# Kernel tuning notes

Measured on AMD Instinct MI355X. Metric: run time of the kernel, lower is better.

## Reference

```python
"""Hybrid autoregressive decoder trunk: DEPTH post-norm (DeepNorm) layers.
Each layer has two sub-layers, both modulated by the per-sequence conditioning
vector c through adaLN shift / scale / gate.
  1. Token mixing with parallel head groups. One combined input projection is
     split by columns into four head groups:
       gated short convolution | RWKV-7 time mixing |
       sliding-window GQA with attention sinks and T5 relative bias |
       S5 complex-diagonal state space.
     The four group outputs are concatenated and pass through one output projection.
  2. Hierarchical mixture of gated-MLP experts: top-1 expert group, then top-2
     experts within that group.
Residual update per sub-layer: x <- LayerNorm(ALPHA * x + (1 + gate(c)) * sublayer(x)).
Inputs:  x (BATCH, SEQ, D_MODEL) float32, c (BATCH, D_MODEL) float32, plus weights.
Output:  (BATCH, SEQ, D_MODEL).
"""
import math
import jax
import jax.numpy as jnp
from jax import lax
import numpy as np

D_MODEL = 2048
BATCH = 2
SEQ = 8192
DEPTH = 2

F32 = jnp.float32
HEAD_DIM = 64
GROUP_WIDTH = D_MODEL // 4
D_MIX = 4 * GROUP_WIDTH
CONV_WIDTH = 3
RWKV_HEADS = GROUP_WIDTH // HEAD_DIM
RWKV_DECAY_RANK = 96
RWKV_A_RANK = 96
RWKV_GATE_RANK = 128
RWKV_GN_EPS = 64e-5
ATT_HEADS = GROUP_WIDTH // HEAD_DIM
ATT_KV_HEADS = max(1, ATT_HEADS // 4)
WINDOW = 128
ATT_BLOCK = 128
N_BUCKETS = 32
NEG_INF = -1e30
S5_CH = 16
S5_GROUPS = GROUP_WIDTH // S5_CH
S5_STATE = 64
N_EXPERT_GROUPS = 4
EXPERTS_PER_GROUP = 8
N_EXPERTS = N_EXPERT_GROUPS * EXPERTS_PER_GROUP
TOP_K = 2
D_EXPERT = D_MODEL // 4
MOE_BLOCK = 128
ALPHA = (2 * DEPTH) ** 0.25
BETA = (8 * DEPTH) ** -0.25
LN_EPS = 1e-5
RW_OFF = 3 * GROUP_WIDTH
RW_COLS = 3 * GROUP_WIDTH + RWKV_DECAY_RANK + RWKV_A_RANK + RWKV_GATE_RANK
ATT_OFF = RW_OFF + RW_COLS
ATT_Q = ATT_HEADS * HEAD_DIM
ATT_KV = ATT_KV_HEADS * HEAD_DIM
S5_OFF = ATT_OFF + ATT_Q + 2 * ATT_KV
N_IN = S5_OFF + GROUP_WIDTH


def layer_norm(x, gain=None, bias=None, eps=LN_EPS):
    x32 = x.astype(F32)
    mean = jnp.mean(x32, axis=-1, keepdims=True)
    var = jnp.mean(jnp.square(x32 - mean), axis=-1, keepdims=True)
    y = (x32 - mean) * lax.rsqrt(var + eps)
    if gain is not None:
        y = y * gain.astype(F32) + bias.astype(F32)
    return y


def ada_input(x, shift, scale):
    return (layer_norm(x) * (1.0 + scale[:, None, :]) + shift[:, None, :]).astype(x.dtype)


def short_conv_mixer(b_gate, c_gate, h, conv_w):
    z = c_gate * h
    z = lax.conv_general_dilated(z, conv_w[:, None, :].astype(z.dtype), window_strides=(1,),
                                 padding=[(CONV_WIDTH - 1, 0)],
                                 dimension_numbers=('NWC', 'WIO', 'NWC'),
                                 feature_group_count=z.shape[-1])
    return b_gate * z


def wkv7_scan(r, decay, k, v, a_vec, b_vec):
    Bsz, _, H, N = r.shape

    def step(state, inp):
        r_t, w_t, k_t, v_t, a_t, b_t = inp
        sa = jnp.einsum('bhvk,bhk->bhv', state, a_t)
        state = (state * w_t[:, :, None, :] + v_t[..., :, None] * k_t[..., None, :]
                 + sa[..., :, None] * b_t[..., None, :])
        return state, jnp.einsum('bhvk,bhk->bhv', state, r_t)

    xs = tuple(jnp.swapaxes(t, 0, 1) for t in (r, decay, k, v, a_vec, b_vec))
    _, ys = lax.scan(step, jnp.zeros((Bsz, H, N, N), F32), xs)
    return jnp.swapaxes(ys, 0, 1)


def rwkv7_mixer(cols, mu, w0, w2, a0, a2, g2, k_k, k_a, r_k, gn_g, gn_b):
    Bsz, S, _ = cols.shape
    G = GROUP_WIDTH
    p = cols.astype(F32)
    p_prev = jnp.pad(p, ((0, 0), (1, 0), (0, 0)))[:, :-1]
    p = p + (p_prev - p) * mu.astype(F32)
    r, k, v = p[..., :G], p[..., G:2 * G], p[..., 2 * G:3 * G]
    o = 3 * G
    w_lo = p[..., o:o + RWKV_DECAY_RANK]
    o += RWKV_DECAY_RANK
    a_lo = p[..., o:o + RWKV_A_RANK]
    o += RWKV_A_RANK
    g_lo = p[..., o:o + RWKV_GATE_RANK]
    w = -jax.nn.softplus(-(w0 + jnp.tanh(w_lo) @ w2)) - 0.5
    decay = jnp.exp(-jnp.exp(w))
    a = jax.nn.sigmoid(a0 + a_lo @ a2)
    g = jax.nn.sigmoid(g_lo) @ g2

    def heads(t):
        return t.reshape(Bsz, S, RWKV_HEADS, HEAD_DIM)

    kk = heads(k * k_k)
    kk = kk / jnp.maximum(jnp.sqrt(jnp.sum(kk * kk, axis=-1, keepdims=True)), 1e-12)
    k = k * (1.0 + (a - 1.0) * k_a)
    rh, kh, vh = heads(r), heads(k), heads(v)
    y = wkv7_scan(rh, heads(decay), kh, vh, -kk, kk * heads(a))
    mean = jnp.mean(y, axis=-1, keepdims=True)
    var = jnp.mean(jnp.square(y - mean), axis=-1, keepdims=True)
    y = ((y - mean) * lax.rsqrt(var + RWKV_GN_EPS)).reshape(Bsz, S, G) * gn_g + gn_b
    bonus = jnp.sum(rh * kh * r_k, axis=-1, keepdims=True) * vh
    return (y + bonus.reshape(Bsz, S, G)) * g


def t5_bucket(rel):
    n = jnp.maximum(rel, 0)
    max_exact = N_BUCKETS // 2
    n_f = jnp.maximum(n, 1).astype(F32)
    large = max_exact + (jnp.log(n_f / max_exact) / math.log(WINDOW / max_exact)
                         * (N_BUCKETS - max_exact)).astype(jnp.int32)
    return jnp.where(n < max_exact, n, jnp.minimum(large, N_BUCKETS - 1))


def swa_sink_attention(q, k, v, sinks, rel_bias):
    Bsz, S, _ = q.shape
    nb = S // ATT_BLOCK
    rep = ATT_HEADS // ATT_KV_HEADS
    qb = q.astype(F32).reshape(Bsz, nb, ATT_BLOCK, ATT_KV_HEADS, rep, HEAD_DIM)

    def with_prev(t):
        t = t.astype(F32).reshape(Bsz, nb, ATT_BLOCK, ATT_KV_HEADS, HEAD_DIM)
        prev = jnp.concatenate([jnp.zeros_like(t[:, :1]), t[:, :-1]], axis=1)
        return jnp.concatenate([prev, t], axis=2)

    kw, vw = with_prev(k), with_prev(v)
    scores = jnp.einsum('bnqgrd,bnkgd->bngrqk', qb, kw) * (HEAD_DIM ** -0.5)
    qi = jnp.arange(ATT_BLOCK)[:, None]
    kj = jnp.arange(2 * ATT_BLOCK)[None, :]
    rel = qi + ATT_BLOCK - kj
    bias = rel_bias.astype(F32)[t5_bucket(rel)]
    bias = jnp.transpose(bias, (2, 0, 1)).reshape(ATT_KV_HEADS, rep, ATT_BLOCK, 2 * ATT_BLOCK)
    key_pos = jnp.arange(nb)[:, None] * ATT_BLOCK + kj - ATT_BLOCK
    valid = ((rel >= 0) & (rel < WINDOW))[None] & (key_pos >= 0)[:, None, :]
    scores = jnp.where(valid[None, :, None, None], scores + bias, NEG_INF)
    sink = jnp.broadcast_to(sinks.astype(F32).reshape(1, 1, ATT_KV_HEADS, rep, 1, 1),
                            scores.shape[:-1] + (1,))
    probs = jax.nn.softmax(jnp.concatenate([scores, sink], axis=-1), axis=-1)[..., :-1]
    out = jnp.einsum('bngrqk,bnkgd->bnqgrd', probs, vw)
    return out.reshape(Bsz, S, ATT_Q)


def s5_mixer(u, lam_re, lam_im, log_dt, b_re, b_im, c_re, c_im, d_skip, glu_w, glu_b):
    Bsz, S, _ = u.shape
    u32 = u.astype(F32).reshape(Bsz, S, S5_GROUPS, S5_CH)
    lr, li = lam_re.astype(F32), lam_im.astype(F32)
    delta = jnp.exp(log_dt.astype(F32))[:, None]
    mag = jnp.exp(lr * delta)
    ab_re, ab_im = mag * jnp.cos(li * delta), mag * jnp.sin(li * delta)
    den = lr * lr + li * li
    z_re = ((ab_re - 1.0) * lr + ab_im * li) / den
    z_im = (ab_im * lr - (ab_re - 1.0) * li) / den
    br, bi = b_re.astype(F32), b_im.astype(F32)
    bb_re = z_re[..., None] * br - z_im[..., None] * bi
    bb_im = z_re[..., None] * bi + z_im[..., None] * br
    bu_re = jnp.einsum('gpc,bsgc->bsgp', bb_re, u32)
    bu_im = jnp.einsum('gpc,bsgc->bsgp', bb_im, u32)
    a_re = jnp.broadcast_to(ab_re, (1, S) + ab_re.shape)
    a_im = jnp.broadcast_to(ab_im, (1, S) + ab_im.shape)

    def combine(e1, e2):
        a1r, a1i, b1r, b1i = e1
        a2r, a2i, b2r, b2i = e2
        return (a2r * a1r - a2i * a1i, a2r * a1i + a2i * a1r,
                a2r * b1r - a2i * b1i + b2r, a2r * b1i + a2i * b1r + b2i)

    _, _, xr, xi = lax.associative_scan(combine, (a_re, a_im, bu_re, bu_im), axis=1)
    y = (jnp.einsum('gcp,bsgp->bsgc', c_re.astype(F32), xr)
         - jnp.einsum('gcp,bsgp->bsgc', c_im.astype(F32), xi)
         + d_skip.astype(F32) * u32)
    y = jax.nn.gelu(y.reshape(Bsz, S, GROUP_WIDTH))
    return y * jax.nn.sigmoid(y @ glu_w.astype(F32) + glu_b.astype(F32))


def hierarchical_moe(h, wg, bg, we, be, w1, w3, w2):
    Bsz, S, D = h.shape
    T = Bsz * S
    ht = h.reshape(T, D)
    h32 = ht.astype(F32)
    g_probs = jax.nn.softmax(h32 @ wg.astype(F32) + bg.astype(F32), axis=-1)
    g_val, g_idx = lax.top_k(g_probs, 1)
    e_logits = (h32 @ we.astype(F32) + be.astype(F32)).reshape(T, N_EXPERT_GROUPS, EXPERTS_PER_GROUP)
    e_logits = jnp.take_along_axis(e_logits, g_idx[:, :, None], axis=1)[:, 0]
    e_val, e_idx = lax.top_k(e_logits, TOP_K)
    weights = jax.nn.softmax(e_val, axis=-1) * g_val
    expert_id = g_idx * EXPERTS_PER_GROUP + e_idx
    n_assign = T * TOP_K
    n_rows = ((n_assign + N_EXPERTS * (MOE_BLOCK - 1) + MOE_BLOCK - 1) // MOE_BLOCK) * MOE_BLOCK
    n_blocks = n_rows // MOE_BLOCK
    flat_e = expert_id.reshape(n_assign)
    flat_tok = jnp.repeat(jnp.arange(T, dtype=jnp.int32), TOP_K)
    order = jnp.argsort(flat_e)
    se, stok, sw = flat_e[order], flat_tok[order], weights.reshape(n_assign)[order]
    counts = jnp.bincount(flat_e, length=N_EXPERTS)
    padded = ((counts + MOE_BLOCK - 1) // MOE_BLOCK) * MOE_BLOCK
    pad_end = jnp.cumsum(padded)
    pad_start = pad_end - padded
    raw_start = jnp.cumsum(counts) - counts
    dest = pad_start[se] + (jnp.arange(n_assign) - raw_start[se])
    row_tok = jnp.zeros((n_rows,), jnp.int32).at[dest].set(stok)
    block_expert = jnp.minimum(
        jnp.searchsorted(pad_end, jnp.arange(n_blocks) * MOE_BLOCK, side='right'), N_EXPERTS - 1)
    xb = ht[row_tok].reshape(n_blocks, MOE_BLOCK, D)

    def expert_block(args):
        xblk, e = args
        return (jax.nn.silu(xblk @ w1[e]) * (xblk @ w3[e])) @ w2[e]

    yr = lax.map(expert_block, (xb, block_expert)).reshape(n_rows, D)
    ya = yr[dest].astype(F32) * sw[:, None]
    return jax.ops.segment_sum(ya, stok, num_segments=T).reshape(Bsz, S, D)


def setup_inputs(seed: int = 0) -> dict:
    key = jax.random.key(seed)
    keys = jax.random.split(key, 48)
    counter = [0]

    def nxt():
        k = keys[counter[0]]
        counter[0] += 1
        return k

    def nrm(shape, scale):
        return jax.random.normal(nxt(), shape, F32) * scale

    def unif(shape, lo, hi):
        return jax.random.uniform(nxt(), shape, F32, lo, hi)

    L, D, G = DEPTH, D_MODEL, GROUP_WIDTH
    col_scale = np.ones((N_IN,), np.float32)
    col_scale[RW_OFF + 2 * G:RW_OFF + 3 * G] = BETA
    col_scale[ATT_OFF + ATT_Q + ATT_KV:ATT_OFF + ATT_Q + 2 * ATT_KV] = BETA
    return {
        'x': nrm((BATCH, SEQ, D), 1.0),
        'c': nrm((BATCH, D), 1.0),
        'w_ada': nrm((L, D, 6 * D), 0.2 * D ** -0.5),
        'b_ada': nrm((L, 6 * D), 0.02),
        'ln_g': 1.0 + nrm((L, 2, D), 0.02),
        'ln_b': nrm((L, 2, D), 0.02),
        'w_in': nrm((L, D, N_IN), D ** -0.5) * jnp.asarray(col_scale),
        'w_out': nrm((L, D_MIX, D), BETA * D_MIX ** -0.5),
        'conv_w': nrm((L, CONV_WIDTH, G), CONV_WIDTH ** -0.5),
        'rwkv_mu': unif((L, RW_COLS), 0.0, 1.0),
        'rwkv_w0': jnp.linspace(-6.0, -1.0, G, dtype=F32)[None] + nrm((L, G), 0.1),
        'rwkv_w2': nrm((L, RWKV_DECAY_RANK, G), 0.1 * RWKV_DECAY_RANK ** -0.5),
        'rwkv_a0': nrm((L, G), 0.1),
        'rwkv_a2': nrm((L, RWKV_A_RANK, G), 0.5 * RWKV_A_RANK ** -0.5),
        'rwkv_g2': nrm((L, RWKV_GATE_RANK, G), RWKV_GATE_RANK ** -0.5),
        'rwkv_kk': 0.85 + nrm((L, G), 0.02),
        'rwkv_ka': 1.0 + nrm((L, G), 0.02),
        'rwkv_rk': -0.04 + nrm((L, RWKV_HEADS, HEAD_DIM), 0.02),
        'rwkv_gn_g': 1.0 + nrm((L, G), 0.02),
        'rwkv_gn_b': nrm((L, G), 0.02),
        'attn_sinks': nrm((L, ATT_HEADS), 0.5),
        'rel_bias': nrm((N_BUCKETS, ATT_HEADS), 0.5),
        's5_lambda_re': -0.5 + nrm((L, S5_GROUPS, S5_STATE), 0.01),
        's5_lambda_im': math.pi * jnp.arange(S5_STATE, dtype=F32)[None, None] + nrm((L, S5_GROUPS, S5_STATE), 0.01),
        's5_log_dt': unif((L, S5_GROUPS), math.log(1e-3), math.log(1e-1)),
        's5_b_re': nrm((L, S5_GROUPS, S5_STATE, S5_CH), (2 * S5_CH) ** -0.5),
        's5_b_im': nrm((L, S5_GROUPS, S5_STATE, S5_CH), (2 * S5_CH) ** -0.5),
        's5_c_re': nrm((L, S5_GROUPS, S5_CH, S5_STATE), S5_STATE ** -0.5),
        's5_c_im': nrm((L, S5_GROUPS, S5_CH, S5_STATE), S5_STATE ** -0.5),
        's5_d': nrm((L, S5_GROUPS, S5_CH), 0.5),
        's5_glu_w': nrm((L, G, G), G ** -0.5),
        's5_glu_b': nrm((L, G), 0.02),
        'router_group_w': nrm((L, D, N_EXPERT_GROUPS), D ** -0.5),
        'router_group_b': nrm((L, N_EXPERT_GROUPS), 0.01),
        'router_expert_w': nrm((L, D, N_EXPERTS), D ** -0.5),
        'router_expert_b': nrm((L, N_EXPERTS), 0.01),
        'moe_w1': nrm((L, N_EXPERTS, D, D_EXPERT), BETA * D ** -0.5),
        'moe_w3': nrm((L, N_EXPERTS, D, D_EXPERT), BETA * D ** -0.5),
        'moe_w2': nrm((L, N_EXPERTS, D_EXPERT, D), BETA * D_EXPERT ** -0.5),
    }


def reference(x, c, w_ada, b_ada, ln_g, ln_b, w_in, w_out, conv_w, rwkv_mu, rwkv_w0, rwkv_w2,
              rwkv_a0, rwkv_a2, rwkv_g2, rwkv_kk, rwkv_ka, rwkv_rk, rwkv_gn_g, rwkv_gn_b,
              attn_sinks, rel_bias, s5_lambda_re, s5_lambda_im, s5_log_dt, s5_b_re, s5_b_im,
              s5_c_re, s5_c_im, s5_d, s5_glu_w, s5_glu_b, router_group_w, router_group_b,
              router_expert_w, router_expert_b, moe_w1, moe_w3, moe_w2):
    dt = x.dtype
    G = GROUP_WIDTH
    for l in range(DEPTH):
        mod = (jax.nn.silu(c) @ w_ada[l] + b_ada[l]).astype(F32)
        sh1, sc1, gt1, sh2, sc2, gt2 = jnp.split(mod, 6, axis=-1)
        h = ada_input(x, sh1, sc1)
        p = h @ w_in[l]
        y_conv = short_conv_mixer(p[..., 0:G], p[..., G:2 * G], p[..., 2 * G:3 * G], conv_w[l])
        y_rwkv = rwkv7_mixer(p[..., RW_OFF:ATT_OFF], rwkv_mu[l], rwkv_w0[l], rwkv_w2[l],
                             rwkv_a0[l], rwkv_a2[l], rwkv_g2[l], rwkv_kk[l], rwkv_ka[l],
                             rwkv_rk[l], rwkv_gn_g[l], rwkv_gn_b[l])
        y_att = swa_sink_attention(p[..., ATT_OFF:ATT_OFF + ATT_Q],
                                   p[..., ATT_OFF + ATT_Q:ATT_OFF + ATT_Q + ATT_KV],
                                   p[..., ATT_OFF + ATT_Q + ATT_KV:S5_OFF],
                                   attn_sinks[l], rel_bias)
        y_ssm = s5_mixer(p[..., S5_OFF:N_IN], s5_lambda_re[l], s5_lambda_im[l], s5_log_dt[l],
                         s5_b_re[l], s5_b_im[l], s5_c_re[l], s5_c_im[l], s5_d[l],
                         s5_glu_w[l], s5_glu_b[l])
        y_mix = jnp.concatenate([t.astype(dt) for t in (y_conv, y_rwkv, y_att, y_ssm)], axis=-1) @ w_out[l]
        x = layer_norm(ALPHA * x.astype(F32) + (1.0 + gt1)[:, None, :] * y_mix.astype(F32),
                       ln_g[l, 0], ln_b[l, 0]).astype(dt)
        h = ada_input(x, sh2, sc2)
        y_moe = hierarchical_moe(h, router_group_w[l], router_group_b[l], router_expert_w[l],
                                 router_expert_b[l], moe_w1[l], moe_w3[l], moe_w2[l])
        x = layer_norm(ALPHA * x.astype(F32) + (1.0 + gt2)[:, None, :] * y_moe.astype(F32),
                       ln_g[l, 1], ln_b[l, 1]).astype(dt)
    return x
```

## Files before the change

### kernel.hip

```cpp
#include <hip/hip_runtime.h>
#include <cstdio>
#include <cstdint>
namespace pg8 {
#define PG8_LAS __attribute__((address_space(3)))
typedef unsigned short bf16_t;
typedef short bf16x8 __attribute__((ext_vector_type(8)));
typedef float f32x4 __attribute__((ext_vector_type(4)));
typedef unsigned u32x4 __attribute__((ext_vector_type(4)));
constexpr int BM = 256, BK = 64, HALF = 128, HTB = HALF * BK * 2  , STAGE_BYTES = 8 * HTB, NXCD = 8, WGM = 8;

__host__ __device__ __forceinline__ int lds_byte(int r, int c) { const int st = (r >> 4) * 2 + (c >> 5), rr = r & 15, cc = c & 31, ob = rr * 64 + cc * 2; return st * 1024 + (ob ^ (((ob >> 9) & 1) << 5)); }
__host__ __device__ __forceinline__ void stage_rc(int b, int& R, int& C) { const int st = b / 1024, sb = b % 1024, swz = sb ^ (((sb >> 9) & 1) << 5); R = (st >> 1) * 16 + swz / 64; C = (st & 1) * 32 + (swz % 64) / 2; }
__host__ __device__ __forceinline__ int perm32(int rho) { const int n = rho >> 4, i = rho & 15; return 8 * (i >> 2) + 4 * n + (i & 3); }


struct Unit { int pm, pn, po; };
struct Gemm { const bf16_t* A; const bf16_t* Bt; int K; };

struct StaticOrder {
    int nM, nN, nwg, G, c;
    __device__ void init(int M, int N, int G_, int c_) { nM = M / BM; nN = N / BM; nwg = nM * nN; G = G_; c = c_; }
    __device__ bool next(int i, Unit& u) const {
        const long L = (long)i * G + c; if (L >= nwg) return false;
        int wgid = (int)L; { const int q = nwg / NXCD, r = nwg % NXCD, xcd = wgid % NXCD, off = wgid / NXCD; wgid = (xcd < r ? xcd * (q + 1) : r * (q + 1) + (xcd - r) * q) + off; }
        const int nig = WGM * nN, gid = wgid / nig, fm = gid * WGM, gsz = (nM - fm) < WGM ? (nM - fm) : WGM;
        u.pm = fm + ((wgid % nig) % gsz); u.pn = (wgid % nig) / gsz; u.po = u.pn; return true;
    }
    __device__ __forceinline__ void a_ready(const Unit&) const {}
    __device__ __forceinline__ void done(const Unit&) const {}
};
struct GroupedOrder {
    int ntiles, npn, G, c; const int* tile_e;
    __device__ bool next(int i, Unit& u) const {
        const int L = i * G + c; if (L >= ntiles * npn) return false;
        const int t = L / npn, pn = L % npn; u.pm = t; u.po = pn; u.pn = tile_e[t] * npn + pn; return true;
    }
    __device__ __forceinline__ void a_ready(const Unit&) const {}
    __device__ __forceinline__ void done(const Unit&) const {}
};
__device__ __forceinline__ unsigned cvt_pk_bf16(float lo, float hi) { unsigned r; asm volatile("s_nop 0\n\tv_cvt_pk_bf16_f32 %0, %1, %2" : "=v"(r) : "v"(lo), "v"(hi)); return r; }
template <class Epi, class Sched, bool ALIGN_EPI = false, bool SP2 = false>
__device__ __forceinline__ void gemm_phase(PG8_LAS unsigned char* lds, const Gemm g, const Sched& S, const Epi& E) {
    int tid_ = threadIdx.x; asm volatile("" : "+v"(tid_));
    const int tid = tid_, wid = __builtin_amdgcn_readfirstlane(tid >> 6), lane = tid & 63, wr = wid >> 2, wc = wid & 3, fr = lane & 15, fq = lane >> 4;
    const int K = g.K, nt = K / BK;
    unsigned voffA[2], voffB[2];
#pragma unroll
    for (int i = 0; i < 2; ++i) { int R, C; stage_rc(tid * 16 + i * 8192, R, C); const int Rb = Epi::PERM ? ((R & ~31) + perm32(R & 31)) : R;
        voffA[i] = (unsigned)(R * K + C) * 2u; voffB[i] = (unsigned)(Rb * K + C) * 2u; }
    const size_t kstep = (size_t)(BK * 2);
    const size_t hstep = (size_t)HALF * K * 2;
    const size_t tstep = 2 * hstep;
    const unsigned ldsw = (unsigned)wid * 1024u;
    const int aoff = lds_byte(wr * 64 + fr, fq * 8), boff = lds_byte(wc * 32 + fr, fq * 8);
#define PG8_SA(b, h) (((b) * 2 + (h)) * HTB)
#define PG8_SB(b, h) ((4 + (b) * 2 + (h)) * HTB)
#define PG8_STAGE(bufoff, gbase, voff) do { _Pragma("unroll") for (int _i = 0; _i < 2; ++_i) \
        __builtin_amdgcn_global_load_lds((const unsigned*)((const char*)(gbase) + (voff)[_i]), (PG8_LAS unsigned*)(lds + (bufoff) + ldsw + _i * 8192), 16, 0, 0); } while (0)
#define PG8_LDA(dst, b, h) do { _Pragma("unroll") for (int m = 0; m < 4; ++m) _Pragma("unroll") for (int k = 0; k < 2; ++k) dst[m][k] = *(const PG8_LAS bf16x8*)(lds + PG8_SA(b, h) + aoff + m * 2048 + k * 1024); } while (0)
#define PG8_LDB(dst, b, h) do { _Pragma("unroll") for (int n = 0; n < 2; ++n) _Pragma("unroll") for (int k = 0; k < 2; ++k) dst[n][k] = *(const PG8_LAS bf16x8*)(lds + PG8_SB(b, h) + boff + n * 2048 + k * 1024); } while (0)
#define PG8_MMA(ai, bj, At, Bt) do { __builtin_amdgcn_s_setprio(1); _Pragma("unroll") for (int m = 0; m < 4; ++m) _Pragma("unroll") for (int n = 0; n < 2; ++n) _Pragma("unroll") for (int k = 0; k < 2; ++k) \
        acc[ai][bj][m][n] = __builtin_amdgcn_mfma_f32_16x16x32_bf16(Bt[n][k], At[m][k], acc[ai][bj][m][n], 0, 0, 0); __builtin_amdgcn_s_setprio(0); } while (0)
#define PG8_WAIT_V(n) asm volatile("s_waitcnt vmcnt(" #n ")" ::: "memory")
#define PG8_WAIT_L(n) asm volatile("s_waitcnt lgkmcnt(" #n ")" ::: "memory")
#define PG8_BAR __builtin_amdgcn_s_barrier()
#define PG8_SCHED __builtin_amdgcn_sched_barrier(0)
    Unit cur, nxt; int ui = 0;
    if (!S.next(0, cur)) return;
    f32x4 acc[2][2][4][2];
#pragma unroll
    for (int a = 0; a < 2; ++a)
#pragma unroll
        for (int b = 0; b < 2; ++b)
#pragma unroll
            for (int m = 0; m < 4; ++m)
#pragma unroll
                for (int n = 0; n < 2; ++n) acc[a][b][m][n] = (f32x4){0.f, 0.f, 0.f, 0.f};
    bf16x8 At[4][2], B0[2][2], B1[2][2];
    const char* cA = (const char*)g.A + (size_t)cur.pm * tstep; const char* cB = (const char*)g.Bt + (size_t)cur.pn * tstep;
    S.a_ready(cur);
    if constexpr (SP2) {
        PG8_STAGE(PG8_SB(0, 0), cB, voffB); PG8_STAGE(PG8_SB(0, 1), cB + hstep, voffB); PG8_STAGE(PG8_SA(0, 0), cA, voffA); PG8_STAGE(PG8_SA(0, 1), cA + hstep, voffA);
        if (wr == 1) PG8_BAR;
        PG8_WAIT_V(2); PG8_BAR;
        PG8_STAGE(PG8_SB(1, 0), cB + kstep, voffB); PG8_STAGE(PG8_SA(1, 0), cA + kstep, voffA); PG8_STAGE(PG8_SB(1, 1), cB + hstep + kstep, voffB);
        PG8_WAIT_V(6); PG8_BAR;
    } else {
        PG8_STAGE(PG8_SB(0, 0), cB, voffB); PG8_STAGE(PG8_SA(0, 0), cA, voffA); PG8_STAGE(PG8_SB(0, 1), cB + hstep, voffB); PG8_STAGE(PG8_SA(0, 1), cA + hstep, voffA);
        if (wr == 1) PG8_BAR;
        PG8_WAIT_V(4); PG8_BAR;
        PG8_STAGE(PG8_SB(1, 0), cB + kstep, voffB); PG8_STAGE(PG8_SA(1, 0), cA + kstep, voffA); PG8_STAGE(PG8_SB(1, 1), cB + hstep + kstep, voffB);
        PG8_WAIT_V(6); PG8_BAR;
    }
    for (;;) {
        const bool has_next = S.next(ui + 1, nxt);
        const char* nA = has_next ? (const char*)g.A + (size_t)nxt.pm * tstep : cA; const char* nB = has_next ? (const char*)g.Bt + (size_t)nxt.pn * tstep : cB;
        for (int t = 0; t < nt; t += 2) {
            const bool last = (t == nt - 2);
            const char* a1 = cA + (size_t)(t + 1) * kstep;
            const char* a2 = last ? nA : cA + (size_t)(t + 2) * kstep; const char* b2 = last ? nB : cB + (size_t)(t + 2) * kstep;
            const char* a3 = a2 + kstep; const char* b3 = b2 + kstep;
            if (last && has_next) S.a_ready(nxt);
            if constexpr (SP2) {
            PG8_LDB(B0, 0, 0); PG8_LDB(B1, 0, 1); PG8_SCHED; PG8_LDA(At, 0, 0); PG8_STAGE(PG8_SA(1, 1), a1 + hstep, voffA);
            PG8_WAIT_V(8); PG8_WAIT_L(0); PG8_BAR; PG8_MMA(0, 0, At, B0); PG8_MMA(0, 1, At, B1); PG8_BAR; PG8_SCHED;
            PG8_LDA(At, 0, 1); PG8_STAGE(PG8_SB(0, 0), b2, voffB); PG8_STAGE(PG8_SB(0, 1), b2 + hstep, voffB); PG8_STAGE(PG8_SA(0, 0), a2, voffA);
            PG8_WAIT_V(8); PG8_WAIT_L(0); PG8_BAR; PG8_MMA(1, 0, At, B0); PG8_MMA(1, 1, At, B1); PG8_BAR; PG8_SCHED;
            PG8_LDB(B0, 1, 0); PG8_LDB(B1, 1, 1); PG8_SCHED; PG8_LDA(At, 1, 0); PG8_STAGE(PG8_SA(0, 1), a2 + hstep, voffA);
            PG8_WAIT_V(8); PG8_WAIT_L(0); PG8_BAR; PG8_MMA(0, 0, At, B0); PG8_MMA(0, 1, At, B1); PG8_BAR; PG8_SCHED;
            PG8_LDA(At, 1, 1); PG8_STAGE(PG8_SB(1, 0), b3, voffB); PG8_STAGE(PG8_SB(1, 1), b3 + hstep, voffB); PG8_STAGE(PG8_SA(1, 0), a3, voffA);
            PG8_WAIT_V(8); PG8_WAIT_L(0); PG8_BAR; PG8_MMA(1, 0, At, B0); PG8_MMA(1, 1, At, B1); PG8_BAR; PG8_SCHED;
            } else {
            PG8_LDB(B0, 0, 0); PG8_SCHED; PG8_LDA(At, 0, 0); PG8_STAGE(PG8_SA(1, 1), a1 + hstep, voffA);
            PG8_WAIT_L(8); PG8_BAR; PG8_WAIT_L(0); PG8_MMA(0, 0, At, B0); PG8_BAR; PG8_SCHED;
            PG8_LDB(B1, 0, 1); PG8_STAGE(PG8_SB(0, 0), b2, voffB);
            PG8_BAR; PG8_WAIT_L(0); PG8_MMA(0, 1, At, B1); PG8_BAR;
            PG8_LDA(At, 0, 1); PG8_STAGE(PG8_SA(0, 0), a2, voffA);
            PG8_BAR; PG8_WAIT_L(0); PG8_MMA(1, 0, At, B0); PG8_BAR; PG8_SCHED;
            PG8_STAGE(PG8_SB(0, 1), b2 + hstep, voffB);
            PG8_WAIT_V(6); PG8_BAR; PG8_MMA(1, 1, At, B1); PG8_BAR;
            PG8_LDB(B0, 1, 0); PG8_SCHED; PG8_LDA(At, 1, 0); PG8_STAGE(PG8_SA(0, 1), a2 + hstep, voffA);
            PG8_WAIT_L(8); PG8_BAR; PG8_WAIT_L(0); PG8_MMA(0, 0, At, B0); PG8_BAR; PG8_SCHED;
            PG8_LDB(B1, 1, 1); PG8_STAGE(PG8_SB(1, 0), b3, voffB);
            PG8_BAR; PG8_WAIT_L(0); PG8_MMA(0, 1, At, B1); PG8_BAR;
            PG8_LDA(At, 1, 1); PG8_STAGE(PG8_SA(1, 0), a3, voffA);
            PG8_BAR; PG8_WAIT_L(0); PG8_MMA(1, 0, At, B0); PG8_BAR; PG8_SCHED;
            PG8_STAGE(PG8_SB(1, 1), b3 + hstep, voffB);
            PG8_WAIT_V(6); PG8_BAR; PG8_MMA(1, 1, At, B1); PG8_BAR;
            }
        }
        if constexpr (ALIGN_EPI) { if (wr == 0) PG8_BAR; }
        if constexpr (!Epi::AFTER_DRAIN) { E(acc, cur, wr, wc, fr, fq); S.done(cur); }
        if (!has_next) break;
#pragma unroll
        for (int a = 0; a < 2; ++a)
#pragma unroll
            for (int b = 0; b < 2; ++b)
#pragma unroll
                for (int m = 0; m < 4; ++m)
#pragma unroll
                    for (int n = 0; n < 2; ++n) acc[a][b][m][n] = (f32x4){0.f, 0.f, 0.f, 0.f};
        cur = nxt; cA = nA; cB = nB; ++ui;
        if constexpr (ALIGN_EPI) { if (wr == 1) PG8_BAR; }
    }
    PG8_WAIT_V(0);
    if constexpr (!ALIGN_EPI) { if (wr == 0) PG8_BAR; }
    PG8_BAR;
    if constexpr (Epi::AFTER_DRAIN) { E.fused(acc, cur, wr, wc, fr, fq, lds, wid, lane); S.done(cur); }
#undef PG8_SA
#undef PG8_SB
#undef PG8_STAGE
#undef PG8_LDA
#undef PG8_LDB
#undef PG8_MMA
#undef PG8_WAIT_V
#undef PG8_WAIT_L
#undef PG8_BAR
#undef PG8_SCHED
}
}

constexpr int D = 2048, BATCH = 2, SEQ = 8192, T = BATCH * SEQ, DEPTH = 2, GW = 512;
constexpr int RW_OFF = 3 * GW, RW_COLS = 3 * GW + 96 + 96 + 128, ATT_OFF = RW_OFF + RW_COLS, S5_OFF = ATT_OFF + 512 + 256, NIN = S5_OFF + GW, NINP = 4864;
static_assert(NIN == 4672 && ATT_OFF == 3392 && S5_OFF == 4160, "column layout");
constexpr int NEXP = 32, DEXP = 512, MAXTILES = 160, MAXROWS = MAXTILES * 256;
constexpr float ALPHA = 1.41421356237f, LN_EPS = 1e-5f, GN_EPS = 64e-5f;
constexpr int NWAVES = 8, NT = 512;
constexpr int KS_MOD = 8;

constexpr size_t MiB = 1u << 20;
constexpr size_t WS_CTL = 0, CTL_ZERO_BYTES = 1 * MiB;
constexpr size_t WS_MODP = 1 * MiB;
constexpr size_t WS_MODF = 4 * MiB;
constexpr size_t WS_WIN = 5 * MiB;
constexpr size_t WS_WOUT = 24 * MiB;
constexpr size_t WS_GLU = 32 * MiB;
constexpr size_t WS_LORA = WS_GLU + MiB / 2;
constexpr size_t WS_ROUT = 33 * MiB;
constexpr size_t WS_S5C = WS_ROUT + MiB / 2;
constexpr size_t WS_MISC = 34 * MiB;
constexpr size_t WS_W13 = 36 * MiB;
constexpr size_t WS_W2 = 164 * MiB;
constexpr size_t WS_H = 228 * MiB;
constexpr size_t WS_Z = 292 * MiB;
constexpr size_t WS_P = 420 * MiB;
constexpr size_t WS_YCAT = 572 * MiB;
constexpr size_t WS_RW = 636 * MiB;
constexpr size_t WS_RWSC = 892 * MiB;
constexpr size_t WS_YS = 894 * MiB;
constexpr size_t WS_S5E = 910 * MiB;
constexpr size_t WS_S5X = 914 * MiB;
constexpr size_t WS_WIN2 = 918 * MiB;
constexpr size_t WS_LORA2 = 937 * MiB, WS_S5C2 = 938 * MiB;
constexpr size_t WS_CK = 939 * MiB;
constexpr size_t WS_END = 1164 * MiB;
constexpr size_t WS_XB = WS_P;
constexpr size_t WS_YR = WS_P;
constexpr size_t WS_HLO = WS_RW;
constexpr size_t WS_HMID = WS_RW + 64 * MiB;
static_assert(WS_P + (size_t)MAXROWS * 2048 * 2 <= WS_RW, "XB overlay");
constexpr size_t MI_COUNTS = 0;
constexpr size_t MI_TILEE = 64 * 1024;
constexpr size_t MI_ROUTE_E = 128 * 1024;
constexpr size_t MI_ROUTE_W = 256 * 1024;
constexpr size_t MI_DEST = 384 * 1024;
constexpr size_t MI_ROWW = 512 * 1024;
constexpr size_t S5C_LAM = 0;
constexpr size_t S5C_BB = 32 * 1024;
constexpr size_t S5C_CP = 32 * 1024 + 256 * 1024;
static_assert(S5C_CP + 32 * 16 * 128 * 2 <= MiB / 2, "S5C");
__device__ __forceinline__ constexpr size_t ws_win(int l) { return (l & 1) ? WS_WIN2 : WS_WIN; }
__device__ __forceinline__ constexpr size_t ws_lora(int l) { return (l & 1) ? WS_LORA2 : WS_LORA; }
__device__ __forceinline__ constexpr size_t ws_s5c(int l) { return (l & 1) ? WS_S5C2 : WS_S5C; }
constexpr int CW_BAR = 4096;

constexpr int RING_OFF = 0, RING_BYTES = 131072;
constexpr int XTRA_OFF = RING_BYTES;
constexpr int LDSCTL_OFF = XTRA_OFF + 16384, MISC_OFF = LDSCTL_OFF + 320;
constexpr int LDS_BYTES = LDSCTL_OFF + 1024;
static_assert(LDS_BYTES <= 163840, "LDS");

#define GAS __attribute__((address_space(1)))
#define LAS __attribute__((address_space(3)))
#define DI __device__ __forceinline__
typedef unsigned short bf16;
typedef unsigned v4u __attribute__((ext_vector_type(4)));
typedef unsigned v2u __attribute__((ext_vector_type(2)));
typedef float f32x4 __attribute__((ext_vector_type(4)));
typedef float f32x2 __attribute__((ext_vector_type(2)));
typedef int i32x2 __attribute__((ext_vector_type(2)));
typedef short bf16x8 __attribute__((ext_vector_type(8)));
typedef GAS unsigned gu32;
#define RLX_AGENT __ATOMIC_RELAXED, __HIP_MEMORY_SCOPE_AGENT
#define LDS_WAIT() asm volatile("s_waitcnt lgkmcnt(0)" ::: "memory")
#define VM_WAIT() asm volatile("s_waitcnt vmcnt(0)" ::: "memory")
using pg8::cvt_pk_bf16;
typedef __bf16 bf2_t __attribute__((ext_vector_type(2)));
DI unsigned cvt_pk_safe(float lo, float hi) { const bf2_t r = __builtin_convertvector((f32x2){lo, hi}, bf2_t); return __builtin_bit_cast(unsigned, r); }
DI float bf_lo(unsigned u) { return __builtin_bit_cast(float, u << 16); }
DI float bf_hi(unsigned u) { return __builtin_bit_cast(float, u & 0xffff0000u); }
DI float bf1(bf16 b) { return __builtin_bit_cast(float, (unsigned)b << 16); }
DI float rcpf_(float x) { return __builtin_amdgcn_rcpf(x); }
DI float sigmoidf_(float x) { return rcpf_(1.f + __expf(-x)); }
DI float siluf_(float x) { return x * rcpf_(1.f + __expf(-x)); }
DI float tanhf_(float x) { const float e = __expf(-2.f * fabsf(x)); const float t = (1.f - e) * rcpf_(1.f + e); return x < 0.f ? -t : t; }
DI float gelu_tanh(float x) { const float u = 0.7978845608028654f * (x + 0.044715f * x * x * x); return 0.5f * x * (1.f + tanhf_(u)); }
template <int CTRL> DI float dppf(float x) { return __builtin_bit_cast(float, __builtin_amdgcn_update_dpp(0, __builtin_bit_cast(int, x), CTRL, 0xF, 0xF, true)); }
DI float allsum16(float x) { x += dppf<0xB1>(x); x += dppf<0x4E>(x); x += dppf<0x141>(x); x += dppf<0x140>(x); return x; }
DI float rdlane(float x, int l) { return __builtin_bit_cast(float, __builtin_amdgcn_readlane(__builtin_bit_cast(int, x), l)); }
DI float wave_sum(float v) { v = allsum16(v); return (rdlane(v, 0) + rdlane(v, 16)) + (rdlane(v, 32) + rdlane(v, 48)); }
DI bf16x8 as_frag(v4u v) { return __builtin_bit_cast(bf16x8, v); }
#define MFMA16(a, b, c) __builtin_amdgcn_mfma_f32_16x16x32_bf16((a), (b), (c), 0, 0, 0)

#define XB_TMO      128
#define XB_XCNT(j)  (256  + 64 * (j))
#define XB_XSUB(j)  (1280 + 64 * (j))
#define XB_XGEN(j)  (2304 + 64 * (j))
#define XB_TOP      3328
#define XB_TOPGEN   3392
#define XCD_BAR_WORDS 3456
#define XB_SPIN_CAP (1u << 18)
__device__ __forceinline__ unsigned xb_ld(unsigned* p)              { return __hip_atomic_load(p, __ATOMIC_RELAXED, __HIP_MEMORY_SCOPE_AGENT); }
__device__ __forceinline__ unsigned xb_add(unsigned* p, unsigned v) { return __hip_atomic_fetch_add(p, v, __ATOMIC_RELAXED, __HIP_MEMORY_SCOPE_AGENT); }
__device__ __forceinline__ unsigned xb_xcc_id() { return (unsigned)__builtin_amdgcn_s_getreg((3 << 11) | 20) & 0xFu; }
#define XB_SPIN(cond, bar) do { unsigned _sp = 0; while (cond) { __builtin_amdgcn_s_sleep(1); \
    if ((++_sp & 255u) == 0u) { if (xb_ld(&(bar)[XB_TMO])) break; if (_sp > XB_SPIN_CAP) { atomicAdd(&(bar)[XB_TMO], 1u); break; } } } } while (0)
struct XcdBarrier { unsigned* bar; unsigned x; volatile LAS unsigned* st; };
__device__ __forceinline__ XcdBarrier xcd_barrier_post(unsigned* bar, volatile LAS unsigned* st) {
    XcdBarrier b; b.bar = bar; b.x = xb_xcc_id(); b.st = st;
    if (threadIdx.x == 0) (void)xb_add(&bar[XB_XCNT(b.x)], 1u);
    return b;
}
__device__ __forceinline__ void xcd_barrier_complete(unsigned* bar, unsigned x, unsigned& nloc, unsigned& nx) {
    const unsigned G = gridDim.x * gridDim.y * gridDim.z;
    unsigned sum, cnt, mine, sp = 0u;
    for (;;) {
        sum = 0u; cnt = 0u; mine = 0u;
#pragma unroll
        for (unsigned j = 0; j < 16; ++j) { const unsigned c = xb_ld(&bar[XB_XCNT(j)]); sum += c; cnt += (c > 0u) ? 1u : 0u; mine = (j == x) ? c : mine; }
        if (sum == G) break;
        __builtin_amdgcn_s_sleep(1);
        if ((++sp & 255u) == 0u) { if (xb_ld(&bar[XB_TMO])) break; if (sp > XB_SPIN_CAP) { atomicAdd(&bar[XB_TMO], 1u); break; } }
    }
    nloc = mine > 0u ? mine : 1u; nx = cnt > 0u ? cnt : 1u;
}
__device__ __forceinline__ void xcd_barrier(const XcdBarrier& b) {
    asm volatile("s_waitcnt vmcnt(0)" ::: "memory");
    __syncthreads();
    if (threadIdx.x == 0) {
        unsigned* bar = b.bar;
        __builtin_amdgcn_s_waitcnt(0);
        unsigned nloc = b.st[0], nx = b.st[1];
        if (nloc == 0u) { xcd_barrier_complete(bar, b.x, nloc, nx); b.st[0] = nloc; b.st[1] = nx; }
        const unsigned old = xb_add(&bar[XB_XSUB(b.x)], 1u);
        const unsigned gen = old / nloc;
        if (old + 1u == (gen + 1u) * nloc) {
            __builtin_amdgcn_fence(__ATOMIC_RELEASE, "agent");
            asm volatile("s_waitcnt vmcnt(0)" ::: "memory");
            const unsigned og = xb_add(&bar[XB_TOP], 1u);
            const unsigned tg = og / nx;
            if (og + 1u == (tg + 1u) * nx) xb_add(&bar[XB_TOPGEN], 1u);
            else XB_SPIN(xb_ld(&bar[XB_TOPGEN]) == tg, bar);
            __builtin_amdgcn_fence(__ATOMIC_ACQUIRE, "agent");
            xb_add(&bar[XB_XGEN(b.x)], 1u);
            asm volatile("s_waitcnt vmcnt(0)" ::: "memory");
        } else {
            XB_SPIN(xb_ld(&bar[XB_XGEN(b.x)]) == gen, bar);
            __builtin_amdgcn_fence(__ATOMIC_ACQUIRE, "agent");
            asm volatile("s_waitcnt vmcnt(0)" ::: "memory");
        }
    }
    __syncthreads();
}

struct Frame {
    LAS unsigned char* lds;
    int tid, lane, wave, G, blk;
};
struct Args { const float* in[39]; float* out; unsigned char* ws; int ph_lo, ph_hi; };
typedef const __attribute__((address_space(4))) Args* KArgs;
DI KArgs launder(KArgs p) { asm volatile("" : "+s"(p)); return p; }
enum { I_X = 0, I_C, I_WADA, I_BADA, I_LNG, I_LNB, I_WIN, I_WOUT, I_CONVW, I_MU, I_W0, I_W2, I_A0, I_A2, I_G2, I_KK, I_KA, I_RK, I_GNG, I_GNB,
       I_SINKS, I_RELB, I_LRE, I_LIM, I_LOGDT, I_BRE, I_BIM, I_CRE, I_CIM, I_S5D, I_GLUW, I_GLUB, I_RGW, I_RGB, I_REW, I_REB, I_MW1, I_MW3, I_MW2 };

DI Frame mkframe(LAS unsigned char* lds) {
    Frame F; int t = threadIdx.x; asm volatile("" : "+v"(t)); int g = gridDim.x, b = blockIdx.x; asm volatile("" : "+s"(g), "+s"(b));
    F.lds = lds; F.tid = t; F.lane = t & 63; F.wave = __builtin_amdgcn_readfirstlane(t >> 6); F.G = g; F.blk = b; return F;
}
DI float mod_val(KArgs A, int l, int b, int col) {
    const float* mp = (const float*)(A->ws + WS_MODP) + ((size_t)(l * KS_MOD) * 2 + b) * 12288 + col;
    float s = A->in[I_BADA][l * 12288 + col];
#pragma unroll
    for (int ks = 0; ks < KS_MOD; ++ks) s += mp[(size_t)ks * 2 * 12288];
    return s;
}
template <bool PARTIAL = false>
DI void stage_mod(KArgs A, LAS float* dst, int l, int which, float add, int tid) {
    const float* mf = (const float*)(A->ws + WS_MODF) + (size_t)l * 2 * 12288 + which * 2048;
    for (int i = tid; i < 2 * 2048; i += NT) { const int b = i >> 11, c = i & 2047; dst[i] = add + (PARTIAL ? mod_val(A, l, b, which * 2048 + c) : mf[b * 12288 + c]); }
}
DI void mod_finalize(KArgs A, const Frame& F, int l) {
    float* mf = (float*)(A->ws + WS_MODF) + (size_t)l * 2 * 12288;
    for (int i = F.blk * NT + F.tid; i < 2 * 12288; i += F.G * NT) { const int b = i / 12288, c = i % 12288; mf[i] = mod_val(A, l, b, c); }
}
constexpr int TSCR = 64 * 65 * 4;
DI void transpose_item(const float* W, int K, int N, bf16* WT, int k0, int n0, int drow0, LAS float* scr, int lane) {
    f32x4 r[16]; const int rs = lane >> 4, cj = 4 * (lane & 15);
#pragma unroll
    for (int i = 0; i < 16; ++i) r[i] = *(const GAS f32x4*)(W + (size_t)(k0 + 4 * i + rs) * N + n0 + cj);
#pragma unroll
    for (int i = 0; i < 16; ++i) { LAS float* d = scr + (4 * i + rs) * 65 + cj; d[0] = r[i].x; d[1] = r[i].y; d[2] = r[i].z; d[3] = r[i].w; }
    LDS_WAIT(); asm volatile("" ::: "memory");
    const int c = lane & 7;
#pragma unroll
    for (int j = 0; j < 8; ++j) { const int n = (lane >> 3) + 8 * j; const LAS float* q = scr + (8 * c) * 65 + n;
        v4u o; o.x = cvt_pk_bf16(q[0 * 65], q[1 * 65]); o.y = cvt_pk_bf16(q[2 * 65], q[3 * 65]); o.z = cvt_pk_bf16(q[4 * 65], q[5 * 65]); o.w = cvt_pk_bf16(q[6 * 65], q[7 * 65]);
        *(GAS v4u*)(WT + (size_t)(drow0 + n) * K + k0 + 8 * c) = o; }
    LDS_WAIT(); asm volatile("" ::: "memory");
}
DI void phase_wprep_a(KArgs A, const Frame& F, int l, int wid, int nw, int parts = 3) {
    LAS float* scr = (LAS float*)(F.lds + RING_OFF + F.wave * TSCR);
    const int gw = wid, NGW = nw;
    if (parts & 1) { const float* W = A->in[I_WIN] + (size_t)l * D * NIN; bf16* WT = (bf16*)(A->ws + ws_win(l));
      constexpr int NB = NIN / 64, ITEMS = (D / 64) * NB;
      for (int it = gw; it < ITEMS; it += NGW) { const int kb = it / NB, nb = it % NB; transpose_item(W, D, NIN, WT, 64 * kb, 64 * nb, 64 * nb, scr, F.lane); }
      for (int i = gw * 64 + F.lane; i < (NINP - NIN) * D / 8; i += NGW * 64) *(GAS v4u*)(WT + (size_t)NIN * D + (size_t)i * 8) = (v4u){0u, 0u, 0u, 0u};
    }
    if (!(parts & 2)) return;
    const int gt = wid * 64 + F.lane, NGT = nw * 64;
    { bf16* L0 = (bf16*)(A->ws + ws_lora(l)); bf16* L1 = L0 + 512 * 96; bf16* L2 = L1 + 512 * 96;
      const float* w2 = A->in[I_W2] + (size_t)l * 96 * 512; const float* a2 = A->in[I_A2] + (size_t)l * 96 * 512; const float* g2 = A->in[I_G2] + (size_t)l * 128 * 512;
      for (int i = gt; i < 512 * 96; i += NGT) { const int n = i / 96, k = i % 96; L0[i] = (bf16)(cvt_pk_bf16(w2[k * 512 + n], 0.f) & 0xffffu); L1[i] = (bf16)(cvt_pk_bf16(a2[k * 512 + n], 0.f) & 0xffffu); }
      for (int i = gt; i < 512 * 128; i += NGT) { const int n = i / 128, k = i % 128; L2[i] = (bf16)(cvt_pk_bf16(g2[k * 512 + n], 0.f) & 0xffffu); }
    }
    { unsigned char* sc = A->ws + ws_s5c(l);
      for (int i = gt; i < 32 * 64; i += NGT) { const int g = i >> 6;
          const float lr = A->in[I_LRE][l * 2048 + i], li = A->in[I_LIM][l * 2048 + i], dt = expf(A->in[I_LOGDT][l * 32 + g]);
          const float mag = expf(lr * dt), ar = mag * cosf(li * dt), ai = mag * sinf(li * dt);
          float pr = ar, pi = ai;
#pragma unroll
          for (int s = 0; s < 6; ++s) { const float nr = pr * pr - pi * pi, ni = 2.f * pr * pi; pr = nr; pi = ni; }
          ((f32x4*)(sc + S5C_LAM))[i] = (f32x4){ar, ai, pr, pi};
          const float den = lr * lr + li * li, zr = ((ar - 1.f) * lr + ai * li) / den, zi = (ai * lr - (ar - 1.f) * li) / den;
          float* bb = (float*)(sc + S5C_BB) + (size_t)i * 32;
          const float* br = A->in[I_BRE] + ((size_t)l * 2048 + i) * 16; const float* bi = A->in[I_BIM] + ((size_t)l * 2048 + i) * 16;
#pragma unroll
          for (int c = 0; c < 16; ++c) { bb[c] = zr * br[c] - zi * bi[c]; bb[16 + c] = zr * bi[c] + zi * br[c]; } }
      bf16* cp = (bf16*)(sc + S5C_CP);
      for (int i = gt; i < 32 * 16 * 128; i += NGT) { const int k = i & 127, gc = i >> 7, p = k >> 1;
          const float v = (k & 1) ? -A->in[I_CIM][((size_t)l * 512 + gc) * 64 + p] : A->in[I_CRE][((size_t)l * 512 + gc) * 64 + p];
          cp[i] = (bf16)(cvt_pk_bf16(v, 0.f) & 0xffffu); }
    }
    {
        constexpr int NCG = 12288 / 256, ITEMS = NCG * KS_MOD, ROWS = D / KS_MOD;
        for (int it = gw; it < ITEMS; it += NGW) {
            const int ll = l, r = it, cg = r / KS_MOD, ks = r % KS_MOD, col = cg * 256 + 4 * F.lane;
            const float* wp = A->in[I_WADA] + ((size_t)ll * D + ks * ROWS) * 12288 + col; const float* cv = A->in[I_C] + ks * ROWS;
            f32x4 a0 = {0.f, 0.f, 0.f, 0.f}, a1 = {0.f, 0.f, 0.f, 0.f};
#pragma unroll 8
            for (int k = 0; k < ROWS; ++k) { const f32x4 w = *(const GAS f32x4*)(wp + (size_t)k * 12288); const float s0 = siluf_(cv[k]), s1 = siluf_(cv[D + k]); a0 += w * s0; a1 += w * s1; }
            float* mp = (float*)(A->ws + WS_MODP) + ((size_t)(ll * KS_MOD + ks) * 2) * 12288 + col;
            *(GAS f32x4*)mp = a0; *(GAS f32x4*)(mp + 12288) = a1;
        }
    }
}
DI void phase_wprep_b(KArgs A, const Frame& F, int l, int gw, int NGW) {
    LAS float* scr = (LAS float*)(F.lds + RING_OFF + F.wave * TSCR);
    constexpr int IT_O = (D / 64) * (D / 64), IT_G = (512 / 64) * (512 / 64), IT_13 = (D / 64) * (DEXP / 64), IT_2 = (DEXP / 64) * (D / 64);
    constexpr int TOTAL = IT_O + IT_G + NEXP * (2 * IT_13 + IT_2);
    for (int it = gw; it < TOTAL; it += NGW) {
        int r = it;
        if (r < IT_O) { const int nbk = D / 64, kb = r / nbk, nb = r % nbk; transpose_item(A->in[I_WOUT] + (size_t)l * D * D, D, D, (bf16*)(A->ws + WS_WOUT), 64 * kb, 64 * nb, 64 * nb, scr, F.lane); continue; } r -= IT_O;
        if (r < IT_G) { const int nbk = 512 / 64, kb = r / nbk, nb = r % nbk; transpose_item(A->in[I_GLUW] + (size_t)l * 512 * 512, 512, 512, (bf16*)(A->ws + WS_GLU), 64 * kb, 64 * nb, 64 * nb, scr, F.lane); continue; } r -= IT_G;
        const int e = r / (2 * IT_13 + IT_2); r %= (2 * IT_13 + IT_2);
        if (r < 2 * IT_13) { const int which = r / IT_13, rr = r % IT_13, nbk = DEXP / 64, kb = rr / nbk, nb = rr % nbk, n0 = 64 * nb;
            const float* W = A->in[which ? I_MW3 : I_MW1] + ((size_t)l * NEXP + e) * D * DEXP;
            const int drow0 = e * 1024 + (n0 >> 7) * 256 + which * 128 + (n0 & 127);
            transpose_item(W, D, DEXP, (bf16*)(A->ws + WS_W13), 64 * kb, n0, drow0, scr, F.lane); continue; }
        r -= 2 * IT_13;
        { const int nbk = D / 64, kb = r / nbk, nb = r % nbk; const float* W = A->in[I_MW2] + ((size_t)l * NEXP + e) * DEXP * D;
          transpose_item(W, DEXP, D, (bf16*)(A->ws + WS_W2), 64 * kb, 64 * nb, e * 2048 + 64 * nb, scr, F.lane); }
    }
    { bf16* hi = (bf16*)(A->ws + WS_ROUT); bf16* lo = hi + 48 * 2048;
      for (int i = gw * 64 + F.lane; i < 48 * 2048; i += NGW * 64) { const int j = i >> 11, k = i & 2047;
          float w = 0.f; if (j < 4) w = A->in[I_RGW][((size_t)l * D + k) * 4 + j]; else if (j < 36) w = A->in[I_REW][((size_t)l * D + k) * 32 + (j - 4)];
          const unsigned h = cvt_pk_bf16(w, 0.f) & 0xffffu; const float wl = w - bf_lo(h);
          hi[i] = (bf16)h; lo[i] = (bf16)(cvt_pk_bf16(wl, 0.f) & 0xffffu); } }
}

DI void row_stats(const f32x4 (&v)[8], float& mean, float& rstd) {
    float s = 0.f;
#pragma unroll
    for (int j = 0; j < 8; ++j) s += (v[j].x + v[j].y) + (v[j].z + v[j].w);
    mean = wave_sum(s) * (1.f / D); float s2 = 0.f;
#pragma unroll
    for (int j = 0; j < 8; ++j) { const f32x4 d = v[j] - mean; s2 += (d.x * d.x + d.y * d.y) + (d.z * d.z + d.w * d.w); }
    rstd = 1.f / sqrtf(wave_sum(s2) * (1.f / D) + LN_EPS);
}
DI void ada_store(const f32x4 (&v)[8], const LAS float* sc1p, const LAS float* sh, bf16* hrow, bf16* lorow, int lane) {
    float mean, rstd; row_stats(v, mean, rstd);
#pragma unroll
    for (int j = 0; j < 8; ++j) { const int c = 4 * (lane + 64 * j);
        const f32x4 a = *(const LAS f32x4*)(sc1p + c), b = *(const LAS f32x4*)(sh + c);
        const f32x4 h = (v[j] - mean) * rstd * a + b;
        v2u o; o.x = cvt_pk_bf16(h.x, h.y); o.y = cvt_pk_bf16(h.z, h.w);
        *(GAS v2u*)(hrow + c) = o;
        if (lorow) { v2u q; q.x = cvt_pk_bf16(h.x - bf_lo(o.x), h.y - bf_hi(o.x)); q.y = cvt_pk_bf16(h.z - bf_lo(o.y), h.w - bf_hi(o.y)); *(GAS v2u*)(lorow + c) = q; } }
}
DI void phase_ln_in(KArgs A, const Frame& F, int l) {
    LAS float* ms = (LAS float*)(F.lds + RING_OFF);
    stage_mod<true>(A, ms + 4096, l, 0, 0.f, F.tid); stage_mod<true>(A, ms, l, 1, 1.f, F.tid);
    mod_finalize(A, F, l);
    __syncthreads();
    const int gw = F.blk * NWAVES + F.wave, NGW = F.G * NWAVES;
    const float* x = A->in[I_X]; bf16* H = (bf16*)(A->ws + WS_H);
    for (int row0 = gw; row0 < T; row0 += 2 * NGW) { f32x4 v[2][8];
#pragma unroll
        for (int r = 0; r < 2; ++r) { const GAS f32x4* xr = (const GAS f32x4*)(x + (size_t)(row0 + r * NGW) * D) + F.lane;
#pragma unroll
            for (int j = 0; j < 8; ++j) v[r][j] = xr[64 * j]; }
#pragma unroll
        for (int r = 0; r < 2; ++r) { const int row = row0 + r * NGW, b = row >> 13; ada_store(v[r], ms + b * 2048, ms + 4096 + b * 2048, H + (size_t)row * D, nullptr, F.lane); } }
    __syncthreads();
}

struct EpiP {
    static constexpr bool PERM = true, AFTER_DRAIN = false;
    bf16* O; int ldc;
    DI void operator()(const f32x4 (&acc)[2][2][4][2], const pg8::Unit& u, int wr, int wc, int fr, int fq) const {
        const int row0 = u.pm * 256 + wr * 64 + fr, col0 = u.po * 256 + wc * 32 + 8 * fq;
#pragma unroll
        for (int ai = 0; ai < 2; ++ai)
#pragma unroll
            for (int m = 0; m < 4; ++m) { bf16* rowp = O + (size_t)(row0 + ai * 128 + m * 16) * ldc + col0;
#pragma unroll
                for (int bj = 0; bj < 2; ++bj) { const f32x4 v0 = acc[ai][bj][m][0], v1 = acc[ai][bj][m][1];
                    v4u w; w.x = cvt_pk_bf16(v0[0], v0[1]); w.y = cvt_pk_bf16(v0[2], v0[3]); w.z = cvt_pk_bf16(v1[0], v1[1]); w.w = cvt_pk_bf16(v1[2], v1[3]);
                    *(GAS v4u*)(rowp + bj * 128) = w; } }
    }
};
struct EpiGlu {
    static constexpr bool PERM = true, AFTER_DRAIN = false;
    const bf16* YS; bf16* O; const float* bias;
    DI void operator()(const f32x4 (&acc)[2][2][4][2], const pg8::Unit& u, int wr, int wc, int fr, int fq) const {
        const int row0 = u.pm * 256 + wr * 64 + fr, col0 = u.po * 256 + wc * 32 + 8 * fq;
#pragma unroll
        for (int ai = 0; ai < 2; ++ai)
#pragma unroll
            for (int m = 0; m < 4; ++m) { const int row = row0 + ai * 128 + m * 16;
#pragma unroll
                for (int bj = 0; bj < 2; ++bj) { const int col = col0 + bj * 128;
                    const v4u y = *(const GAS v4u*)(YS + (size_t)row * 512 + col);
                    const f32x4 b0 = *(const GAS f32x4*)(bias + col), b1 = *(const GAS f32x4*)(bias + col + 4);
                    const f32x4 v0 = acc[ai][bj][m][0] + b0, v1 = acc[ai][bj][m][1] + b1;
                    v4u w;
                    w.x = cvt_pk_bf16(bf_lo(y.x) * sigmoidf_(v0[0]), bf_hi(y.x) * sigmoidf_(v0[1]));
                    w.y = cvt_pk_bf16(bf_lo(y.y) * sigmoidf_(v0[2]), bf_hi(y.y) * sigmoidf_(v0[3]));
                    w.z = cvt_pk_bf16(bf_lo(y.z) * sigmoidf_(v1[0]), bf_hi(y.z) * sigmoidf_(v1[1]));
                    w.w = cvt_pk_bf16(bf_lo(y.w) * sigmoidf_(v1[2]), bf_hi(y.w) * sigmoidf_(v1[3]));
                    *(GAS v4u*)(O + (size_t)row * D + 1536 + col) = w; } }
    }
};
struct EpiZ {
    static constexpr bool PERM = false, AFTER_DRAIN = false;
    const float* X; float* Z; const LAS float* g1p;
    DI void operator()(const f32x4 (&acc)[2][2][4][2], const pg8::Unit& u, int wr, int wc, int fr, int fq) const {
        const int row0 = u.pm * 256 + wr * 64 + fr, col0 = u.po * 256 + wc * 32 + 4 * fq; const int b = (u.pm * 256) >> 13;
        f32x4 gv[2][2];
#pragma unroll
        for (int bj = 0; bj < 2; ++bj)
#pragma unroll
            for (int n = 0; n < 2; ++n) gv[bj][n] = *(const LAS f32x4*)(g1p + b * 2048 + col0 + bj * 128 + n * 16);
#pragma unroll
        for (int ai = 0; ai < 2; ++ai)
#pragma unroll
            for (int m = 0; m < 4; ++m) { const size_t ro = (size_t)(row0 + ai * 128 + m * 16) * D + col0;
#pragma unroll
                for (int bj = 0; bj < 2; ++bj)
#pragma unroll
                    for (int n = 0; n < 2; ++n) { const f32x4 xv = *(const GAS f32x4*)(X + ro + bj * 128 + n * 16);
                        *(GAS f32x4*)(Z + ro + bj * 128 + n * 16) = xv * ALPHA + gv[bj][n] * acc[ai][bj][m][n]; } }
    }
};
struct EpiMoeA {
    static constexpr bool PERM = true, AFTER_DRAIN = false;
    bf16* O;
    DI void operator()(const f32x4 (&acc)[2][2][4][2], const pg8::Unit& u, int wr, int wc, int fr, int fq) const {
        const int row0 = u.pm * 256 + wr * 64 + fr, col0 = u.po * 128 + wc * 32 + 8 * fq;
#pragma unroll
        for (int ai = 0; ai < 2; ++ai)
#pragma unroll
            for (int m = 0; m < 4; ++m) { const f32x4 a0 = acc[ai][0][m][0], a1 = acc[ai][0][m][1], b0 = acc[ai][1][m][0], b1 = acc[ai][1][m][1];
                v4u w; w.x = cvt_pk_bf16(siluf_(a0[0]) * b0[0], siluf_(a0[1]) * b0[1]); w.y = cvt_pk_bf16(siluf_(a0[2]) * b0[2], siluf_(a0[3]) * b0[3]);
                w.z = cvt_pk_bf16(siluf_(a1[0]) * b1[0], siluf_(a1[1]) * b1[1]); w.w = cvt_pk_bf16(siluf_(a1[2]) * b1[2], siluf_(a1[3]) * b1[3]);
                *(GAS v4u*)(O + (size_t)(row0 + ai * 128 + m * 16) * DEXP + col0) = w; }
    }
};
struct EpiMoeB {
    static constexpr bool PERM = true, AFTER_DRAIN = false;
    bf16* O; const float* roww;
    DI void operator()(const f32x4 (&acc)[2][2][4][2], const pg8::Unit& u, int wr, int wc, int fr, int fq) const {
        const int row0 = u.pm * 256 + wr * 64 + fr, col0 = u.po * 256 + wc * 32 + 8 * fq;
#pragma unroll
        for (int ai = 0; ai < 2; ++ai)
#pragma unroll
            for (int m = 0; m < 4; ++m) { const int row = row0 + ai * 128 + m * 16; const float s = roww[row]; bf16* rowp = O + (size_t)row * D + col0;
#pragma unroll
                for (int bj = 0; bj < 2; ++bj) { const f32x4 v0 = acc[ai][bj][m][0] * s, v1 = acc[ai][bj][m][1] * s;
                    v4u w; w.x = cvt_pk_bf16(v0[0], v0[1]); w.y = cvt_pk_bf16(v0[2], v0[3]); w.z = cvt_pk_bf16(v1[0], v1[1]); w.w = cvt_pk_bf16(v1[2], v1[3]);
                    *(GAS v4u*)(rowp + bj * 128) = w; } }
    }
};

DI void conv_part(KArgs A, const Frame& F, int l, int gw, int NGW) {
    const bf16* P = (const bf16*)(A->ws + WS_P); bf16* Y = (bf16*)(A->ws + WS_YCAT); const float* cw = A->in[I_CONVW] + (size_t)l * 3 * GW;
    for (int i = gw * 64 + F.lane; i < T * 64; i += NGW * 64) { const int t = i >> 6, c = (i & 63) * 8, ts = t & (SEQ - 1);
        const bf16* pr = P + (size_t)t * NINP + c;
        const v4u bg = *(const GAS v4u*)pr, c0 = *(const GAS v4u*)(pr + 512), h0 = *(const GAS v4u*)(pr + 1024);
        v4u c1 = {0u, 0u, 0u, 0u}, h1 = c1, c2 = c1, h2 = c1;
        if (ts >= 1) { c1 = *(const GAS v4u*)(pr - NINP + 512); h1 = *(const GAS v4u*)(pr - NINP + 1024); }
        if (ts >= 2) { c2 = *(const GAS v4u*)(pr - 2 * NINP + 512); h2 = *(const GAS v4u*)(pr - 2 * NINP + 1024); }
        const unsigned bgv[4] = {bg.x, bg.y, bg.z, bg.w}, c0v[4] = {c0.x, c0.y, c0.z, c0.w}, h0v[4] = {h0.x, h0.y, h0.z, h0.w}, c1v[4] = {c1.x, c1.y, c1.z, c1.w},
                       h1v[4] = {h1.x, h1.y, h1.z, h1.w}, c2v[4] = {c2.x, c2.y, c2.z, c2.w}, h2v[4] = {h2.x, h2.y, h2.z, h2.w};
        unsigned o[4];
#pragma unroll
        for (int k = 0; k < 4; ++k) {
            const float w0a = cw[c + 2 * k], w1a = cw[GW + c + 2 * k], w2a = cw[2 * GW + c + 2 * k], w0b = cw[c + 2 * k + 1], w1b = cw[GW + c + 2 * k + 1], w2b = cw[2 * GW + c + 2 * k + 1];
            const float ya = bf_lo(bgv[k]) * (w0a * bf_lo(c2v[k]) * bf_lo(h2v[k]) + w1a * bf_lo(c1v[k]) * bf_lo(h1v[k]) + w2a * bf_lo(c0v[k]) * bf_lo(h0v[k]));
            const float yb = bf_hi(bgv[k]) * (w0b * bf_hi(c2v[k]) * bf_hi(h2v[k]) + w1b * bf_hi(c1v[k]) * bf_hi(h1v[k]) + w2b * bf_hi(c0v[k]) * bf_hi(h0v[k]));
            o[k] = cvt_pk_bf16(ya, yb); }
        *(GAS v4u*)(Y + (size_t)t * D + c) = (v4u){o[0], o[1], o[2], o[3]}; }
}

constexpr int AK_PITCH = 144, AV_PITCH = 528;
constexpr int ATT_K_OFF = 0, ATT_V_OFF = 256 * AK_PITCH, ATT_B_OFF = ATT_V_OFF + 64 * AV_PITCH;
DI void attn_part(KArgs A, const Frame& F, int l, int blk0, int nblk, int item0, int item1) {
    const bf16* P = (const bf16*)(A->ws + WS_P); bf16* Y = (bf16*)(A->ws + WS_YCAT);
    LAS unsigned char* Ks = F.lds + RING_OFF + ATT_K_OFF; LAS unsigned char* Vs = F.lds + RING_OFF + ATT_V_OFF; LAS float* Bs = (LAS float*)(F.lds + RING_OFF + ATT_B_OFF);
    const int lane = F.lane, fr = lane & 15, fq = lane >> 4, w = F.wave;
    for (int item = item0 + (F.blk - blk0); item < item1; item += nblk) {
        const int b = item >> 7, g = (item >> 6) & 1, n = item & 63;
        const int tok0 = b * SEQ + 128 * (n - 1);
        for (int id = F.tid; id < 2048; id += NT) { const int key = id & 255, part = id >> 8; const bool ok = (n > 0) || (key >= 128);
            v4u kv = {0u, 0u, 0u, 0u}, vv = {0u, 0u, 0u, 0u};
            if (ok) { const bf16* src = P + (size_t)(tok0 + key) * NINP + ATT_OFF + 512 + 64 * g + 8 * part; kv = *(const GAS v4u*)src; vv = *(const GAS v4u*)(src + 128); }
            *(LAS v4u*)(Ks + key * AK_PITCH + 16 * part) = kv;
            LAS bf16* vd = (LAS bf16*)(Vs + (8 * part) * AV_PITCH) + key;
            vd[0 * (AV_PITCH / 2)] = (bf16)(vv.x & 0xffffu); vd[1 * (AV_PITCH / 2)] = (bf16)(vv.x >> 16); vd[2 * (AV_PITCH / 2)] = (bf16)(vv.y & 0xffffu); vd[3 * (AV_PITCH / 2)] = (bf16)(vv.y >> 16);
            vd[4 * (AV_PITCH / 2)] = (bf16)(vv.z & 0xffffu); vd[5 * (AV_PITCH / 2)] = (bf16)(vv.z >> 16); vd[6 * (AV_PITCH / 2)] = (bf16)(vv.w & 0xffffu); vd[7 * (AV_PITCH / 2)] = (bf16)(vv.w >> 16); }
        { const int r = F.tid >> 7, rel = F.tid & 127;
          int bucket = rel; if (rel >= 16) { bucket = 16 + (int)(logf((float)rel * (1.f / 16.f)) / logf(8.f) * 16.f); bucket = bucket < 31 ? bucket : 31; }
          Bs[r * 128 + rel] = A->in[I_RELB][bucket * 8 + 4 * g + r]; }
        __syncthreads();
        const int qi = 16 * w + fr, qtok = b * SEQ + 128 * n + qi;
#pragma unroll 1
        for (int r = 0; r < 4; ++r) { const int h = 4 * g + r;
            const bf16* qp = P + (size_t)qtok * NINP + ATT_OFF + 64 * h + 8 * fq;
            const bf16x8 q0 = as_frag(*(const GAS v4u*)qp), q1 = as_frag(*(const GAS v4u*)(qp + 32));
            const float sink = A->in[I_SINKS][l * 8 + h];
            f32x4 s[9]; float mx = sink;
#pragma unroll
            for (int kt = 0; kt < 9; ++kt) { const int nt = w + kt;
                const LAS unsigned char* kp = Ks + (16 * nt + fr) * AK_PITCH + 16 * fq;
                f32x4 acc = {0.f, 0.f, 0.f, 0.f};
                acc = MFMA16(as_frag(*(const LAS v4u*)kp), q0, acc); acc = MFMA16(as_frag(*(const LAS v4u*)(kp + 64)), q1, acc);
#pragma unroll
                for (int i = 0; i < 4; ++i) { const int j = 16 * nt + 4 * fq + i, rel = qi + 128 - j; const bool ok = (rel >= 0) && (rel < 128) && ((n > 0) || (j >= 128));
                    const float sc = ok ? acc[i] * 0.125f + Bs[r * 128 + (rel & 127)] : -1e30f; acc[i] = sc; mx = fmaxf(mx, sc); }
                s[kt] = acc; }
            mx = fmaxf(mx, __shfl_xor(mx, 16)); mx = fmaxf(mx, __shfl_xor(mx, 32));
            float den = 0.f;
#pragma unroll
            for (int kt = 0; kt < 9; ++kt)
#pragma unroll
                for (int i = 0; i < 4; ++i) { const float p = s[kt][i] > -1e29f ? __expf(s[kt][i] - mx) : 0.f; s[kt][i] = p; den += p; }
            den += __shfl_xor(den, 16); den += __shfl_xor(den, 32); den += __expf(sink - mx);
            const float inv = 1.f / den;
            f32x4 o[4];
#pragma unroll
            for (int dt = 0; dt < 4; ++dt) o[dt] = (f32x4){0.f, 0.f, 0.f, 0.f};
#pragma unroll
            for (int sp = 0; sp < 5; ++sp) { const int k0 = 2 * sp, k1 = 2 * sp + 1;
                v4u pf; pf.x = cvt_pk_bf16(s[k0][0], s[k0][1]); pf.y = cvt_pk_bf16(s[k0][2], s[k0][3]);
                if (k1 < 9) { pf.z = cvt_pk_bf16(s[k1 < 9 ? k1 : 8][0], s[k1 < 9 ? k1 : 8][1]); pf.w = cvt_pk_bf16(s[k1 < 9 ? k1 : 8][2], s[k1 < 9 ? k1 : 8][3]); } else { pf.z = 0u; pf.w = 0u; }
                int t0 = w + k0, t1 = w + k1; t1 = t1 < 16 ? t1 : 15;
#pragma unroll
                for (int dt = 0; dt < 4; ++dt) { const LAS unsigned char* vp = Vs + (16 * dt + fr) * AV_PITCH + 8 * fq;
                    const v2u va = *(const LAS v2u*)(vp + 32 * t0), vb = *(const LAS v2u*)(vp + 32 * t1);
                    o[dt] = MFMA16(as_frag((v4u){va.x, va.y, vb.x, vb.y}), as_frag(pf), o[dt]); } }
            bf16* op = Y + (size_t)qtok * D + 1024 + 64 * h + 4 * fq;
#pragma unroll
            for (int dt = 0; dt < 4; ++dt) { v2u ov; ov.x = cvt_pk_bf16(o[dt][0] * inv, o[dt][1] * inv); ov.y = cvt_pk_bf16(o[dt][2] * inv, o[dt][3] * inv); *(GAS v2u*)(op + 16 * dt) = ov; }
        }
        __syncthreads();
    }
}

DI void lerp8(const bf16* cur, const bf16* prv, bool has_prev, const float* mu, float (&o)[8]) {
    const v4u a = *(const GAS v4u*)cur; v4u b = {0u, 0u, 0u, 0u}; if (has_prev) b = *(const GAS v4u*)prv;
    const f32x4 m0 = *(const GAS f32x4*)mu, m1 = *(const GAS f32x4*)(mu + 4);
    const float av[8] = {bf_lo(a.x), bf_hi(a.x), bf_lo(a.y), bf_hi(a.y), bf_lo(a.z), bf_hi(a.z), bf_lo(a.w), bf_hi(a.w)};
    const float bv[8] = {bf_lo(b.x), bf_hi(b.x), bf_lo(b.y), bf_hi(b.y), bf_lo(b.z), bf_hi(b.z), bf_lo(b.w), bf_hi(b.w)};
    const float mv[8] = {m0.x, m0.y, m0.z, m0.w, m1.x, m1.y, m1.z, m1.w};
#pragma unroll
    for (int i = 0; i < 8; ++i) o[i] = av[i] + (bv[i] - av[i]) * mv[i];
}
DI void lerp4(const bf16* cur, const bf16* prv, bool has_prev, const float* mu, float (&o)[4]) {
    const v2u a = *(const GAS v2u*)cur; v2u b = {0u, 0u}; if (has_prev) b = *(const GAS v2u*)prv;
    const f32x4 m0 = *(const GAS f32x4*)mu;
    o[0] = bf_lo(a.x) + (bf_lo(b.x) - bf_lo(a.x)) * m0.x; o[1] = bf_hi(a.x) + (bf_hi(b.x) - bf_hi(a.x)) * m0.y;
    o[2] = bf_lo(a.y) + (bf_lo(b.y) - bf_lo(a.y)) * m0.z; o[3] = bf_hi(a.y) + (bf_hi(b.y) - bf_hi(a.y)) * m0.w;
}
constexpr size_t RWB = (size_t)T * GW;
constexpr int RP_L0 = 0, RP_L1 = 64 * 208, RP_L2 = 2 * 64 * 208, RP_PRM = RP_L2 + 64 * 272, RP_MUL = RP_PRM + 2048, RP_END = RP_MUL + 1280;
DI void rwkv_prep_part(KArgs A, const Frame& F, int l, int blk0, int nblk) {
    const bf16* P = (const bf16*)(A->ws + WS_P); float* RW = (float*)(A->ws + WS_RW); f32x4* SC = (f32x4*)(A->ws + WS_RWSC);
    const bf16* L0 = (const bf16*)(A->ws + ws_lora(l)); const bf16* L1 = L0 + 512 * 96; const bf16* L2 = L1 + 512 * 96;
    const float* mu = A->in[I_MU] + (size_t)l * RW_COLS;
    const int lane = F.lane, fr = lane & 15, fq = lane >> 4, h = (F.blk - blk0) & 7;
    LAS unsigned char* lb = F.lds + RING_OFF;
    for (int i = F.tid; i < 64 * 12; i += NT) { const int r = i / 12, p = i % 12;
        *(LAS v4u*)(lb + RP_L0 + r * 208 + 16 * p) = *(const GAS v4u*)(L0 + (size_t)(64 * h + r) * 96 + 8 * p); *(LAS v4u*)(lb + RP_L1 + r * 208 + 16 * p) = *(const GAS v4u*)(L1 + (size_t)(64 * h + r) * 96 + 8 * p); }
    for (int i = F.tid; i < 64 * 16; i += NT) { const int r = i >> 4, p = i & 15; *(LAS v4u*)(lb + RP_L2 + r * 272 + 16 * p) = *(const GAS v4u*)(L2 + (size_t)(64 * h + r) * 128 + 8 * p); }
    { LAS float* prm = (LAS float*)(lb + RP_PRM);
      if (F.tid < 64) { const int c = 64 * h + F.tid; prm[F.tid] = A->in[I_W0][l * GW + c]; prm[64 + F.tid] = A->in[I_A0][l * GW + c]; prm[128 + F.tid] = A->in[I_KK][l * GW + c]; prm[192 + F.tid] = A->in[I_KA][l * GW + c];
          prm[256 + F.tid] = A->in[I_RK][l * GW + c]; prm[320 + F.tid] = mu[c]; prm[384 + F.tid] = mu[512 + c]; prm[448 + F.tid] = mu[1024 + c]; }
      if (F.tid >= 128 && F.tid < 128 + 320) ((LAS float*)(lb + RP_MUL))[F.tid - 128] = mu[1536 + F.tid - 128]; }
    __syncthreads();
    const LAS float* prm = (const LAS float*)(lb + RP_PRM); const LAS float* mul = (const LAS float*)(lb + RP_MUL);
#pragma unroll 1
    for (int j = 0; j < 4; ++j) {
        const int tg = ((F.blk - blk0) >> 3) + 32 * (F.wave + 8 * j), t = tg * 16 + fr; const bool hp = (t & (SEQ - 1)) != 0;
        const bf16* pc = P + (size_t)t * NINP + RW_OFF; const bf16* pp = pc - NINP;
        v4u la[10], lp[10]; v2u xa[3][4], xb[3][4];
#pragma unroll
        for (int s2 = 0; s2 < 10; ++s2) { const int c = 1536 + 32 * s2 + 8 * fq; la[s2] = *(const GAS v4u*)(pc + c); lp[s2] = (v4u){0u, 0u, 0u, 0u}; if (hp) lp[s2] = *(const GAS v4u*)(pp + c); }
#pragma unroll
        for (int q = 0; q < 3; ++q)
#pragma unroll
            for (int nt = 0; nt < 4; ++nt) { const int c = 512 * q + 64 * h + 16 * nt + 4 * fq; xa[q][nt] = *(const GAS v2u*)(pc + c); xb[q][nt] = (v2u){0u, 0u}; if (hp) xb[q][nt] = *(const GAS v2u*)(pp + c); }
        bf16x8 fx[10];
#pragma unroll
        for (int s2 = 0; s2 < 10; ++s2) { const f32x4 m0 = *(const LAS f32x4*)(mul + 32 * s2 + 8 * fq), m1 = *(const LAS f32x4*)(mul + 32 * s2 + 8 * fq + 4);
            const v4u a = la[s2], b = lp[s2];
            float v[8] = {bf_lo(a.x), bf_hi(a.x), bf_lo(a.y), bf_hi(a.y), bf_lo(a.z), bf_hi(a.z), bf_lo(a.w), bf_hi(a.w)};
            const float bv[8] = {bf_lo(b.x), bf_hi(b.x), bf_lo(b.y), bf_hi(b.y), bf_lo(b.z), bf_hi(b.z), bf_lo(b.w), bf_hi(b.w)};
            const float mv[8] = {m0.x, m0.y, m0.z, m0.w, m1.x, m1.y, m1.z, m1.w};
#pragma unroll
            for (int i = 0; i < 8; ++i) { v[i] = v[i] + (bv[i] - v[i]) * mv[i]; if (s2 < 3) v[i] = tanhf_(v[i]); else if (s2 >= 6) v[i] = sigmoidf_(v[i]); }
            v4u o; o.x = cvt_pk_bf16(v[0], v[1]); o.y = cvt_pk_bf16(v[2], v[3]); o.z = cvt_pk_bf16(v[4], v[5]); o.w = cvt_pk_bf16(v[6], v[7]); fx[s2] = as_frag(o); }
        f32x4 r4[4], k4[4], v4[4];
#pragma unroll
        for (int nt = 0; nt < 4; ++nt) {
#define RP_LERP(dst_, q_) do { const f32x4 m_ = *(const LAS f32x4*)(prm + 320 + 64 * (q_) + 16 * nt + 4 * fq); const v2u a_ = xa[q_][nt], b_ = xb[q_][nt]; \
            dst_ = (f32x4){bf_lo(a_.x) + (bf_lo(b_.x) - bf_lo(a_.x)) * m_.x, bf_hi(a_.x) + (bf_hi(b_.x) - bf_hi(a_.x)) * m_.y, bf_lo(a_.y) + (bf_lo(b_.y) - bf_lo(a_.y)) * m_.z, bf_hi(a_.y) + (bf_hi(b_.y) - bf_hi(a_.y)) * m_.w}; } while (0)
            RP_LERP(r4[nt], 0); RP_LERP(k4[nt], 1); RP_LERP(v4[nt], 2);
#undef RP_LERP
        }
        float ss = 0.f;
#pragma unroll
        for (int nt = 0; nt < 4; ++nt) { const f32x4 kkw = *(const LAS f32x4*)(prm + 128 + 16 * nt + 4 * fq);
#pragma unroll
            for (int i = 0; i < 4; ++i) { const float kq = k4[nt][i] * kkw[i]; ss += kq * kq; } }
        ss += __shfl_xor(ss, 16); ss += __shfl_xor(ss, 32);
        const float inv = rcpf_(fmaxf(sqrtf(ss), 1e-12f));
        float br = 0.f, kr = 0.f, rkr = 0.f;
#pragma unroll
        for (int nt = 0; nt < 4; ++nt) { const int row = 16 * nt + fr;
            f32x4 aw = {0.f, 0.f, 0.f, 0.f}, ac = aw, ag = aw;
#pragma unroll
            for (int s2 = 0; s2 < 3; ++s2) { aw = MFMA16(as_frag(*(const LAS v4u*)(lb + RP_L0 + row * 208 + 64 * s2 + 16 * fq)), fx[s2], aw); ac = MFMA16(as_frag(*(const LAS v4u*)(lb + RP_L1 + row * 208 + 64 * s2 + 16 * fq)), fx[3 + s2], ac); }
#pragma unroll
            for (int s2 = 0; s2 < 4; ++s2) ag = MFMA16(as_frag(*(const LAS v4u*)(lb + RP_L2 + row * 272 + 64 * s2 + 16 * fq)), fx[6 + s2], ag);
            const int cl = 16 * nt + 4 * fq, c = 64 * h + cl;
            const f32x4 w0 = *(const LAS f32x4*)(prm + cl), a0 = *(const LAS f32x4*)(prm + 64 + cl), kkw = *(const LAS f32x4*)(prm + 128 + cl), kaw = *(const LAS f32x4*)(prm + 192 + cl), rkw = *(const LAS f32x4*)(prm + 256 + cl);
            f32x4 o_wr, o_kp, o_de, o_v, o_g, o_al, o_be;
#pragma unroll
            for (int i = 0; i < 4; ++i) {
                const float x = -(w0[i] + aw[i]);
                const float sp = (x > 20.f) ? x : __logf(1.f + __expf(x));
                const float wv = -sp - 0.5f, de = __expf(-__expf(wv));
                const float a = sigmoidf_(a0[i] + ac[i]);
                const float kn = k4[nt][i] * kkw[i] * inv, be = kn * a;
                const float kpv = k4[nt][i] * (1.f + (a - 1.f) * kaw[i]);
                o_al[i] = -kn; o_be[i] = be; o_de[i] = de; o_wr[i] = de * r4[nt][i]; o_kp[i] = kpv; o_v[i] = v4[nt][i]; o_g[i] = ag[i];
                br += be * r4[nt][i]; kr += kpv * r4[nt][i]; rkr += r4[nt][i] * kpv * rkw[i]; }
            const size_t o = (size_t)t * GW + c;
            *(GAS f32x4*)(RW + 1 * RWB + o) = o_de;
#define RW_ST16(k_, v_) *(GAS v2u*)((bf16*)(RW + (k_) * RWB) + o) = (v2u){cvt_pk_safe((v_)[0], (v_)[1]), cvt_pk_safe((v_)[2], (v_)[3])}
            RW_ST16(0, o_al); RW_ST16(2, o_wr); RW_ST16(3, o_kp); RW_ST16(4, o_be); RW_ST16(5, o_v); RW_ST16(6, o_g); }
#undef RW_ST16
        br += __shfl_xor(br, 16); br += __shfl_xor(br, 32); kr += __shfl_xor(kr, 16); kr += __shfl_xor(kr, 32); rkr += __shfl_xor(rkr, 16); rkr += __shfl_xor(rkr, 32);
        if (fq == 0) SC[(size_t)t * 8 + h] = (f32x4){br, kr, rkr, 0.f};
    }
    __syncthreads();
}

template <bool FINAL>
DI void s5_pass(KArgs A, const Frame& F, int l, int gw, int NGW) {
    const bf16* P = (const bf16*)(A->ws + WS_P); const unsigned char* sc = A->ws + ws_s5c(l);
    f32x2* E = (f32x2*)(A->ws + WS_S5E); const f32x2* X0 = (const f32x2*)(A->ws + WS_S5X); bf16* YS = (bf16*)(A->ws + WS_YS);
    const int lane = F.lane, fr = lane & 15, fq = lane >> 4;
    constexpr int XP = 272;
    LAS unsigned char* xs = F.lds + RING_OFF + F.wave * (32 * XP);
    for (int item = gw; item < BATCH * 32 * 128; item += NGW) {
        const int b = item >> 12, g = (item >> 7) & 31, ch = item & 127, t0 = b * SEQ + 64 * ch;
        const f32x4 lam = ((const f32x4*)(sc + S5C_LAM))[g * 64 + lane];
        float bre[16], bim[16];
        { const f32x4* bp = (const f32x4*)((const float*)(sc + S5C_BB) + (size_t)(g * 64 + lane) * 32);
#pragma unroll
          for (int q = 0; q < 4; ++q) { const f32x4 a = bp[q], c = bp[4 + q]; bre[4 * q] = a.x; bre[4 * q + 1] = a.y; bre[4 * q + 2] = a.z; bre[4 * q + 3] = a.w; bim[4 * q] = c.x; bim[4 * q + 1] = c.y; bim[4 * q + 2] = c.z; bim[4 * q + 3] = c.w; } }
        const bf16* up = P + (size_t)(t0 + lane) * NINP + S5_OFF + 16 * g;
        const v4u u0 = *(const GAS v4u*)up, u1 = *(const GAS v4u*)(up + 8);
        const unsigned uw[8] = {u0.x, u0.y, u0.z, u0.w, u1.x, u1.y, u1.z, u1.w};
        float xr = 0.f, xi = 0.f;
        if (FINAL) { const f32x2 x0 = X0[(size_t)item * 64 + lane]; xr = x0.x; xi = x0.y; }
        bf16x8 cf[4];
        if (FINAL) {
#pragma unroll
            for (int s = 0; s < 4; ++s) cf[s] = as_frag(*(const GAS v4u*)((const bf16*)(sc + S5C_CP) + (size_t)(g * 16 + fr) * 128 + 32 * s + 8 * fq)); }
#pragma unroll 1
        for (int half = 0; half < 2; ++half) {
#pragma unroll 4
            for (int tt = 0; tt < 32; ++tt) { const int tl = half * 32 + tt;
                float br_ = 0.f, bi_ = 0.f;
#pragma unroll
                for (int k = 0; k < 8; ++k) { const unsigned uu = (unsigned)__builtin_amdgcn_readlane((int)uw[k], tl);
                    const float ua = bf_lo(uu), ub = bf_hi(uu);
                    br_ += bre[2 * k] * ua + bre[2 * k + 1] * ub; bi_ += bim[2 * k] * ua + bim[2 * k + 1] * ub; }
                const float nr = lam.x * xr - lam.y * xi + br_, ni = lam.x * xi + lam.y * xr + bi_; xr = nr; xi = ni;
                if (FINAL) *(LAS unsigned*)(xs + tt * XP + 4 * lane) = cvt_pk_bf16(xr, xi); }
            if (FINAL) {
                LDS_WAIT();
#pragma unroll
                for (int mt = 0; mt < 2; ++mt) { f32x4 acc = {0.f, 0.f, 0.f, 0.f};
#pragma unroll
                    for (int s = 0; s < 4; ++s) acc = MFMA16(cf[s], as_frag(*(const LAS v4u*)(xs + (16 * mt + fr) * XP + 64 * s + 16 * fq)), acc);
                    const int t = t0 + half * 32 + 16 * mt + fr, c = 16 * g + 4 * fq;
                    const v2u uq = *(const GAS v2u*)(P + (size_t)t * NINP + S5_OFF + c); const f32x4 dk = *(const GAS f32x4*)(A->in[I_S5D] + l * GW + c);
                    const float y0 = gelu_tanh(acc[0] + dk.x * bf_lo(uq.x)), y1 = gelu_tanh(acc[1] + dk.y * bf_hi(uq.x)), y2 = gelu_tanh(acc[2] + dk.z * bf_lo(uq.y)), y3 = gelu_tanh(acc[3] + dk.w * bf_hi(uq.y));
                    v2u o; o.x = cvt_pk_bf16(y0, y1); o.y = cvt_pk_bf16(y2, y3); *(GAS v2u*)(YS + (size_t)t * GW + c) = o; }
                LDS_WAIT();
            }
        }
        if (!FINAL) E[(size_t)item * 64 + lane] = (f32x2){xr, xi};
    }
}
DI void s5_carry(KArgs A, const Frame& F, int l, int blk0) {
    const int i = (F.blk - blk0) * NT + F.tid; if (i < 0 || i >= BATCH * 32 * 64) return;
    const int bg = i >> 6, p = i & 63, g = bg & 31;
    const f32x4 lam = ((const f32x4*)(A->ws + ws_s5c(l) + S5C_LAM))[g * 64 + p];
    const f32x2* E = (const f32x2*)(A->ws + WS_S5E) + (size_t)bg * 128 * 64 + p; f32x2* X0 = (f32x2*)(A->ws + WS_S5X) + (size_t)bg * 128 * 64 + p;
    float xr = 0.f, xi = 0.f;
#pragma unroll 1
    for (int c0 = 0; c0 < 128; c0 += 32) { f32x2 e[32];
#pragma unroll
        for (int k = 0; k < 32; ++k) e[k] = E[(size_t)(c0 + k) * 64];
#pragma unroll
        for (int k = 0; k < 32; ++k) { X0[(size_t)(c0 + k) * 64] = (f32x2){xr, xi}; const float nr = lam.z * xr - lam.w * xi + e[k].x, ni = lam.z * xi + lam.w * xr + e[k].y; xr = nr; xi = ni; } }
}

constexpr int SCH = 32;
constexpr int SB_VEC = 5 * SCH * 64 * 4, SB_V = SCH * 16 * 4, SB_SC = SCH * 8, SB_BYTES = SB_VEC + SB_V + SB_SC;
DI void rwkv_scan(KArgs A, const Frame& F, int blk_) {
    const int bh = blk_ >> 2, q = blk_ & 3, b = bh >> 3, h = bh & 7;
    const float* RW = (const float*)(A->ws + WS_RW); const f32x4* SC = (const f32x4*)(A->ws + WS_RWSC); float* Yo = (float*)(A->ws + WS_RW) + 7 * RWB;
    const int lane = F.lane, w = F.wave;
    const bool loader = (w >= 4); const int lt = F.tid - 256;
    const int rho = lane >> 4, kq = lane & 15;
    f32x2 sa = {0.f, 0.f}, sb = {0.f, 0.f};
    constexpr int NCH = SEQ / SCH;
#define SCAN_LOAD(c_) do { const size_t tb_ = (size_t)b * SEQ + (size_t)(c_) * SCH; \
        _Pragma("unroll") for (int i = 0; i < 4; ++i) { const int idx = lt + 256 * i, ai = idx >> 8, arr = ai + (ai > 0), rem = idx & 255, row = rem >> 3, c8 = rem & 7; \
            rvh[i] = *(const GAS v4u*)((const bf16*)(RW + (size_t)arr * RWB) + (tb_ + row) * GW + 64 * h + 8 * c8); } \
        _Pragma("unroll") for (int i = 0; i < 2; ++i) { const int idx = lt + 256 * i, row = idx >> 4, c4 = idx & 15; rvd[i] = *(const GAS f32x4*)(RW + 1 * RWB + (tb_ + row) * GW + 64 * h + 4 * c4); } \
        if (lt < 64) { const int row = lt >> 1, c8 = lt & 1; rvv = *(const GAS v4u*)((const bf16*)(RW + 5 * RWB) + (tb_ + row) * GW + 64 * h + 16 * q + 8 * c8); } \
        else if (lt >= 128 && lt < 128 + SCH) { rsc = SC[(tb_ + (lt - 128)) * 8 + h]; } } while (0)
#define SCAN_UNPK(d_, u_) do { *(LAS f32x4*)(d_) = (f32x4){bf_lo((u_).x), bf_hi((u_).x), bf_lo((u_).y), bf_hi((u_).y)}; *(LAS f32x4*)((d_) + 16) = (f32x4){bf_lo((u_).z), bf_hi((u_).z), bf_lo((u_).w), bf_hi((u_).w)}; } while (0)
#define SCAN_STORE(buf_) do { LAS unsigned char* base_ = F.lds + RING_OFF + (buf_) * SB_BYTES; \
        _Pragma("unroll") for (int i = 0; i < 4; ++i) { const int idx = lt + 256 * i, ai = idx >> 8, arr = ai + (ai > 0), rem = idx & 255, row = rem >> 3, c8 = rem & 7; \
            SCAN_UNPK(base_ + ((arr * SCH + row) * 64 + 8 * c8) * 4, rvh[i]); } \
        _Pragma("unroll") for (int i = 0; i < 2; ++i) { const int idx = lt + 256 * i; *(LAS f32x4*)(base_ + (1 * SCH * 64) * 4 + idx * 16) = rvd[i]; } \
        if (lt < 64) { SCAN_UNPK(base_ + SB_VEC + lt * 32, rvv); } \
        else if (lt >= 128 && lt < 128 + SCH) *(LAS f32x2*)(base_ + SB_VEC + SB_V + (lt - 128) * 8) = (f32x2){rsc.x, rsc.y}; } while (0)
#define SCAN_LD(P_, t_) do { const LAS unsigned char* p_ = base + (t_) * 256 + 16 * kq; \
        P_##al = *(const LAS f32x4*)(p_); P_##de = *(const LAS f32x4*)(p_ + 1 * SCH * 256); P_##wr = *(const LAS f32x4*)(p_ + 2 * SCH * 256); \
        P_##kp = *(const LAS f32x4*)(p_ + 3 * SCH * 256); P_##be = *(const LAS f32x4*)(p_ + 4 * SCH * 256); \
        P_##vt = *(const LAS float*)(base + SB_VEC + ((t_) * 16 + 4 * w + rho) * 4); P_##sc = *(const LAS f32x2*)(base + SB_VEC + SB_V + (t_) * 8); } while (0)
#define SCAN_STEP(P_, t_) do { \
        f32x2 pa2 = sa * (f32x2){P_##al.x, P_##al.y} + sb * (f32x2){P_##al.z, P_##al.w}, py2 = sa * (f32x2){P_##wr.x, P_##wr.y} + sb * (f32x2){P_##wr.z, P_##wr.w}; \
        float pa = allsum16(pa2.x + pa2.y), py = allsum16(py2.x + py2.y); \
        sa = sa * (f32x2){P_##de.x, P_##de.y} + (f32x2){P_##kp.x, P_##kp.y} * P_##vt + (f32x2){P_##be.x, P_##be.y} * pa; \
        sb = sb * (f32x2){P_##de.z, P_##de.w} + (f32x2){P_##kp.z, P_##kp.w} * P_##vt + (f32x2){P_##be.z, P_##be.w} * pa; \
        const float y_ = py + pa * P_##sc.x + P_##vt * P_##sc.y; ysel = (kq == ((t_) & 15)) ? y_ : ysel; } while (0)
    if (loader) { v4u rvh[4], rvv = {0u, 0u, 0u, 0u}; f32x4 rvd[2], rsc = {0.f, 0.f, 0.f, 0.f}; SCAN_LOAD(0); SCAN_STORE(0); }
    __syncthreads();
#pragma unroll 1
    for (int c = 0; c < NCH; ++c) {
        if (loader) {
            if (c + 1 < NCH) { v4u rvh[4], rvv = {0u, 0u, 0u, 0u}; f32x4 rvd[2], rsc = {0.f, 0.f, 0.f, 0.f}; SCAN_LOAD(c + 1); SCAN_STORE((c + 1) & 1); }
        } else {
            const LAS unsigned char* base = F.lds + RING_OFF + (c & 1) * SB_BYTES;
            const size_t tb = (size_t)b * SEQ + (size_t)c * SCH;
            float* yp = Yo + (tb + kq) * GW + 64 * h + 16 * q + 4 * w + rho;
            f32x4 A_al, A_de, A_wr, A_kp, A_be, B_al, B_de, B_wr, B_kp, B_be; float A_vt, B_vt; f32x2 A_sc, B_sc; float ysel = 0.f;
            SCAN_LD(A_, 0);
#pragma unroll
            for (int t = 0; t < SCH; t += 2) {
                SCAN_LD(B_, t + 1); __builtin_amdgcn_sched_barrier(0);
                SCAN_STEP(A_, t); __builtin_amdgcn_sched_barrier(0);
                if (t + 2 < SCH) SCAN_LD(A_, t + 2);
                __builtin_amdgcn_sched_barrier(0);
                SCAN_STEP(B_, t + 1); __builtin_amdgcn_sched_barrier(0);
                if ((t & 15) == 14) yp[(size_t)(t - 14) * GW] = ysel;
            }
        }
        __syncthreads();
    }
#undef SCAN_LD
#undef SCAN_STEP
}
#define CKEN 7
constexpr int S2WG = 16;
#define CK_SEL_MASK 0
#define CK_SEL_VAL 0
#ifndef CHUNK_Y_TO_Z
#define CHUNK_Y_TO_Z 0
#endif
constexpr int CK_BT = 0, CK_KT = 8192, CK_RT = 16384, CK_VT = 24576  , CK_WT = 32768  , CK_U0T = 40960  , CK_S0 = 49152  ,
              CK_MTH = 57344, CK_MTL = 65536  , CK_GT = 73728  ,
              CK_BTT = 90112  , CK_KTT = 98304  , CK_WTT = 106496  , CK_PC = 114688  , CK_STRIDE = 114944;
DI unsigned short bfbits(float x) { return (unsigned short)(cvt_pk_safe(x, 0.f) & 0xffffu); }
DI v4u ld16(const unsigned char* p) { return *(const GAS v4u*)p; }
DI v2u ld8(const unsigned char* p) { return *(const GAS v2u*)p; }
DI float ldfc(const float* p) { return *p; }
#define CK_SYNC() do { asm volatile("s_waitcnt vmcnt(0)" ::: "memory"); __builtin_amdgcn_fence(__ATOMIC_ACQUIRE, "agent"); asm volatile("s_waitcnt vmcnt(0)" ::: "memory"); } while (0)

DI void rwkv_chunk_stage1(KArgs A, const Frame& F, int item, LAS float* xs) {
    const int b = item >> 10, h = (item >> 7) & 7, c = item & 127, lane = F.lane, fr = lane & 15, fq = lane >> 4;
    const size_t t0 = (size_t)b * SEQ + 64 * c;
    const float* RW = (const float*)(A->ws + WS_RW);
    unsigned char* ck = A->ws + WS_CK + (size_t)item * CK_STRIDE;
    float* atf = (float*)(A->ws + WS_RW) + (size_t)(item >> 10) * 2 * RWB + RWB / 2 + (size_t)(item & 1023) * 4096;
    const float* dec = RW + 1 * RWB + t0 * GW + 64 * h + lane;
    const bf16* pal = (const bf16*)(RW + 0 * RWB) + t0 * GW + 64 * h + lane; const bf16* pwr = (const bf16*)(RW + 2 * RWB) + t0 * GW + 64 * h + lane;
    const bf16* pkp = (const bf16*)(RW + 3 * RWB) + t0 * GW + 64 * h + lane; const bf16* pbe = (const bf16*)(RW + 4 * RWB) + t0 * GW + 64 * h + lane;
    const bf16* pvv = (const bf16*)(RW + 5 * RWB) + t0 * GW + 64 * h + lane;
    unsigned btp[32], ktp[32];
    float P = 1.f;
    {
        unsigned short* oAT = (unsigned short*)(ck + CK_S0) + lane; unsigned short* oBT = (unsigned short*)(ck + CK_BT) + lane; unsigned short* oKT = (unsigned short*)(ck + CK_KT) + lane; unsigned short* oRT = (unsigned short*)(ck + CK_RT) + lane;
        float pb = 0.f, pk = 0.f;
#pragma unroll
        for (int t = 0; t < 64; ++t) {
            const float d = dec[(size_t)t * GW], al = bf1(pal[(size_t)t * GW]), wr = bf1(pwr[(size_t)t * GW]), kp = bf1(pkp[(size_t)t * GW]), be = bf1(pbe[(size_t)t * GW]);
            const float Pm = P; P *= d; const float Pi = 1.f / P;
            const float at = al * Pm, bt = be * Pi, kt = kp * Pi, rt = wr * Pm;
            atf[t * 64 + lane] = at;
            oAT[t * 64] = bfbits(at); oBT[t * 64] = bfbits(bt); oKT[t * 64] = bfbits(kt); oRT[t * 64] = bfbits(rt);
            if (t & 1) { btp[t >> 1] = cvt_pk_safe(pb, bt); ktp[t >> 1] = cvt_pk_safe(pk, kt); } else { pb = bt; pk = kt; }
            if ((t & 15) == 15) __builtin_amdgcn_sched_barrier(0);
        }
        *(GAS float*)((float*)(ck + CK_PC) + lane) = P;
#pragma unroll
        for (int q = 0; q < 8; ++q) { *(GAS v4u*)(ck + CK_BTT + lane * 128 + 16 * q) = (v4u){btp[4 * q], btp[4 * q + 1], btp[4 * q + 2], btp[4 * q + 3]};
            *(GAS v4u*)(ck + CK_KTT + lane * 128 + 16 * q) = (v4u){ktp[4 * q], ktp[4 * q + 1], ktp[4 * q + 2], ktp[4 * q + 3]}; }
    }
    __builtin_amdgcn_sched_barrier(0);
    {
#pragma unroll
        for (int q = 0; q < 8; ++q) { unsigned w[4];
#pragma unroll
            for (int e = 0; e < 4; ++e) w[e] = (unsigned)pvv[(size_t)(8 * q + 2 * e) * GW] | ((unsigned)pvv[(size_t)(8 * q + 2 * e + 1) * GW] << 16);
            *(GAS v4u*)(ck + CK_VT + lane * 128 + 16 * q) = (v4u){w[0], w[1], w[2], w[3]}; }
    }
    CK_SYNC();
#pragma unroll 1
    for (int tt = 0; tt < 4; ++tt) {
        const bf16x8 fa0 = as_frag(ld16(ck + CK_S0 + (16 * tt + fr) * 128 + 16 * fq)), fa1 = as_frag(ld16(ck + CK_S0 + (16 * tt + fr) * 128 + 64 + 16 * fq));
        f32x4 aak[4];
#pragma unroll
        for (int tj = 0; tj < 4; ++tj) { aak[tj] = (f32x4){0.f, 0.f, 0.f, 0.f};
            if (tj <= tt) {
                const unsigned char* rb = ck + CK_BT + (16 * tj + fr) * 128 + 16 * fq; const unsigned char* rk = ck + CK_KT + (16 * tj + fr) * 128 + 16 * fq;
                f32x4 dab = {0.f, 0.f, 0.f, 0.f}, dak = dab;
                dab = MFMA16(as_frag(ld16(rb)), fa0, dab); dab = MFMA16(as_frag(ld16(rb + 64)), fa1, dab);
                dak = MFMA16(as_frag(ld16(rk)), fa0, dak); dak = MFMA16(as_frag(ld16(rk + 64)), fa1, dak);
                if (tj == tt) {
#pragma unroll
                    for (int i = 0; i < 4; ++i) { const bool keep = (4 * fq + i) < fr; dab[i] = keep ? dab[i] : 0.f; dak[i] = keep ? dak[i] : 0.f; } }
                *(LAS f32x4*)(xs + (16 * tt + fr) * 64 + 16 * tj + 4 * fq) = dab;
                aak[tj] = dak; } }
        f32x4 ru[4] = {{0.f, 0.f, 0.f, 0.f}, {0.f, 0.f, 0.f, 0.f}, {0.f, 0.f, 0.f, 0.f}, {0.f, 0.f, 0.f, 0.f}};
#pragma unroll
        for (int s = 0; s < 2; ++s) { if (2 * s <= tt) {
            v4u pf; pf.x = cvt_pk_safe(aak[2 * s][0], aak[2 * s][1]); pf.y = cvt_pk_safe(aak[2 * s][2], aak[2 * s][3]); pf.z = cvt_pk_safe(aak[2 * s + 1][0], aak[2 * s + 1][1]); pf.w = cvt_pk_safe(aak[2 * s + 1][2], aak[2 * s + 1][3]);
#pragma unroll
            for (int tv = 0; tv < 4; ++tv) { const unsigned char* rv = ck + CK_VT + (16 * tv + fr) * 128 + 64 * s + 8 * fq; const v2u va = ld8(rv), vb = ld8(rv + 32);
                ru[tv] = MFMA16(as_frag((v4u){va.x, va.y, vb.x, vb.y}), as_frag(pf), ru[tv]); } } }
#pragma unroll
        for (int tv = 0; tv < 4; ++tv) *(GAS f32x4*)(ck + CK_MTH + ((16 * tt + fr) * 64 + 16 * tv + 4 * fq) * 4) = ru[tv];
    }
    CK_SYNC(); LDS_WAIT();
#define CK_SOLVE(x_) do { _Pragma("unroll") for (int t = 1; t < 64; ++t) { float acc_ = x_[t]; \
            _Pragma("unroll") for (int jb = 0; jb < t; jb += 4) { const f32x4 a4 = *(const LAS f32x4*)(xs + t * 64 + jb); \
                acc_ += a4.x * x_[jb]; if (jb + 1 < t) acc_ += a4.y * x_[jb + 1]; if (jb + 2 < t) acc_ += a4.z * x_[jb + 2]; if (jb + 3 < t) acc_ += a4.w * x_[jb + 3]; } \
            x_[t] = acc_; } } while (0)
    {
        float xw[64];
#pragma unroll
        for (int t = 0; t < 64; ++t) xw[t] = ldfc(atf + t * 64 + lane);
        CK_SOLVE(xw);
        unsigned short* oWT = (unsigned short*)(ck + CK_WT) + lane;
#pragma unroll
        for (int t = 0; t < 64; ++t) oWT[t * 64] = bfbits(xw[t]);
#pragma unroll
        for (int q = 0; q < 8; ++q) *(GAS v4u*)(ck + CK_WTT + lane * 128 + 16 * q) = (v4u){cvt_pk_safe(xw[8 * q], xw[8 * q + 1]), cvt_pk_safe(xw[8 * q + 2], xw[8 * q + 3]), cvt_pk_safe(xw[8 * q + 4], xw[8 * q + 5]), cvt_pk_safe(xw[8 * q + 6], xw[8 * q + 7])};
    }
    __builtin_amdgcn_sched_barrier(0);
    {
        float xu[64]; const float* ru = (const float*)(ck + CK_MTH) + lane;
#pragma unroll
        for (int t = 0; t < 64; ++t) xu[t] = ldfc(ru + t * 64);
        CK_SOLVE(xu);
#pragma unroll
        for (int q = 0; q < 8; ++q) *(GAS v4u*)(ck + CK_U0T + lane * 128 + 16 * q) = (v4u){cvt_pk_safe(xu[8 * q], xu[8 * q + 1]), cvt_pk_safe(xu[8 * q + 2], xu[8 * q + 3]), cvt_pk_safe(xu[8 * q + 4], xu[8 * q + 5]), cvt_pk_safe(xu[8 * q + 6], xu[8 * q + 7])};
    }
#undef CK_SOLVE
    CK_SYNC();
    const float* pc = (const float*)(ck + CK_PC);
#pragma unroll 1
    for (int t2 = 0; t2 < 4; ++t2) {
        const bf16x8 fb0 = as_frag(ld16(ck + CK_BTT + (16 * t2 + fr) * 128 + 16 * fq)), fb1 = as_frag(ld16(ck + CK_BTT + (16 * t2 + fr) * 128 + 64 + 16 * fq));
        const float pck = ldfc(pc + 16 * t2 + fr);
        unsigned hw[4][2];
#pragma unroll
        for (int t1 = 0; t1 < 4; ++t1) { const unsigned char* rw = ck + CK_WTT + (16 * t1 + fr) * 128 + 16 * fq;
            f32x4 d = {0.f, 0.f, 0.f, 0.f}; d = MFMA16(as_frag(ld16(rw)), fb0, d); d = MFMA16(as_frag(ld16(rw + 64)), fb1, d);
            float m[4];
#pragma unroll
            for (int i = 0; i < 4; ++i) { m[i] = (d[i] + ((t1 == t2 && 4 * fq + i == fr) ? 1.f : 0.f)) * pck; }
            hw[t1][0] = cvt_pk_safe(m[0], m[1]); hw[t1][1] = cvt_pk_safe(m[2], m[3]); }
#pragma unroll
        for (int sx = 0; sx < 2; ++sx) *(GAS v4u*)(ck + CK_MTH + ((t2 * 2 + sx) * 64 + lane) * 16) = (v4u){hw[2 * sx][0], hw[2 * sx][1], hw[2 * sx + 1][0], hw[2 * sx + 1][1]}; }
#pragma unroll 1
    for (int tv = 0; tv < 4; ++tv) {
        const unsigned char* ru = ck + CK_U0T + (16 * tv + fr) * 128 + 16 * fq; const unsigned char* rv = ck + CK_VT + (16 * tv + fr) * 128 + 16 * fq;
        const bf16x8 fu0 = as_frag(ld16(ru)), fu1 = as_frag(ld16(ru + 64)), fv0 = as_frag(ld16(rv)), fv1 = as_frag(ld16(rv + 64));
#pragma unroll
        for (int t2 = 0; t2 < 4; ++t2) { const unsigned char* rb = ck + CK_BTT + (16 * t2 + fr) * 128 + 16 * fq; const unsigned char* rk = ck + CK_KTT + (16 * t2 + fr) * 128 + 16 * fq;
            f32x4 d = {0.f, 0.f, 0.f, 0.f};
            d = MFMA16(as_frag(ld16(rb)), fu0, d); d = MFMA16(as_frag(ld16(rb + 64)), fu1, d); d = MFMA16(as_frag(ld16(rk)), fv0, d); d = MFMA16(as_frag(ld16(rk + 64)), fv1, d);
            const f32x4 pr = *(const GAS f32x4*)(pc + 16 * t2 + 4 * fq);
            *(GAS f32x4*)(ck + CK_GT + ((tv * 4 + t2) * 64 + lane) * 16) = d * pr; } }
}
DI void rwkv_chunk_stage2(KArgs A, const Frame& F, int bh, int vt) {
    const int lane = F.lane, fr = lane & 15, fq = lane >> 4;
    f32x4 acc[4] = {{0.f, 0.f, 0.f, 0.f}, {0.f, 0.f, 0.f, 0.f}, {0.f, 0.f, 0.f, 0.f}, {0.f, 0.f, 0.f, 0.f}};
    unsigned char* ck0 = A->ws + WS_CK + (size_t)(bh * 128) * CK_STRIDE;
    const unsigned voff = (unsigned)lane * 16u;
#define S2_GLD(d_, sb_, imm_) asm volatile("global_load_dwordx4 %0, %1, %2 offset:" #imm_ : "=&v"(d_) : "v"(voff), "s"(sb_) : "memory")
#define S2_LOAD(P_, c_) do { const unsigned char* ck_ = ck0 + (size_t)(c_) * CK_STRIDE; const unsigned char* sg = ck_ + CK_GT + vt * 4096; const unsigned char* sm0 = ck_ + CK_MTH; const unsigned char* sm1 = ck_ + CK_MTH + 4096; \
        S2_GLD(P_##g[0], sg, 0); S2_GLD(P_##g[1], sg, 1024); S2_GLD(P_##g[2], sg, 2048); S2_GLD(P_##g[3], sg, 3072); \
        S2_GLD(P_##m[0][0], sm0, 0); S2_GLD(P_##m[0][1], sm0, 1024); S2_GLD(P_##m[1][0], sm0, 2048); S2_GLD(P_##m[1][1], sm0, 3072); \
        S2_GLD(P_##m[2][0], sm1, 0); S2_GLD(P_##m[2][1], sm1, 1024); S2_GLD(P_##m[3][0], sm1, 2048); S2_GLD(P_##m[3][1], sm1, 3072); } while (0)
#define S2_WAIT(P_, N_) do { asm volatile("s_waitcnt vmcnt(" #N_ ")" : "+v"(P_##g[0]), "+v"(P_##g[1]), "+v"(P_##g[2]), "+v"(P_##g[3]), "+v"(P_##m[0][0]), "+v"(P_##m[0][1]), "+v"(P_##m[1][0]), "+v"(P_##m[1][1]), \
        "+v"(P_##m[2][0]), "+v"(P_##m[2][1]), "+v"(P_##m[3][0]), "+v"(P_##m[3][1]) :: "memory"); } while (0)
#define S2_STEP(P_, c_) do { unsigned char* ck_ = ck0 + (size_t)(c_) * CK_STRIDE; v4u sh[2]; \
        _Pragma("unroll") for (int s = 0; s < 2; ++s) { \
            const unsigned a0 = cvt_pk_safe(acc[2 * s][0], acc[2 * s][1]), a1 = cvt_pk_safe(acc[2 * s][2], acc[2 * s][3]), b0 = cvt_pk_safe(acc[2 * s + 1][0], acc[2 * s + 1][1]), b1 = cvt_pk_safe(acc[2 * s + 1][2], acc[2 * s + 1][3]); \
            sh[s] = (v4u){a0, a1, b0, b1}; \
            *(GAS v2u*)(ck_ + CK_S0 + (16 * vt + fr) * 128 + (32 * s + 4 * fq) * 2) = (v2u){a0, a1}; \
            *(GAS v2u*)(ck_ + CK_S0 + (16 * vt + fr) * 128 + (32 * s + 16 + 4 * fq) * 2) = (v2u){b0, b1}; } \
        _Pragma("unroll") for (int t2 = 0; t2 < 4; ++t2) { f32x4 d = P_##g[t2]; \
            d = MFMA16(as_frag(P_##m[t2][0]), as_frag(sh[0]), d); d = MFMA16(as_frag(P_##m[t2][1]), as_frag(sh[1]), d); acc[t2] = d; } } while (0)
    f32x4 Ag[4], Bg[4], Cg[4]; v4u Am[4][2], Bm[4][2], Cm[4][2];
    S2_LOAD(A, 0); S2_LOAD(B, 1); S2_LOAD(C, 2);
    S2_WAIT(A, 24); S2_STEP(A, 0); S2_LOAD(A, 3);
    S2_WAIT(B, 28); S2_STEP(B, 1); S2_LOAD(B, 4);
    S2_WAIT(C, 32); S2_STEP(C, 2); S2_LOAD(C, 5);
#pragma unroll 1
    for (int c = 3; c < 126; c += 3) {
        S2_WAIT(A, 32); S2_STEP(A, c); S2_LOAD(A, c + 3);
        S2_WAIT(B, 32); S2_STEP(B, c + 1); if (c + 4 < 128) S2_LOAD(B, c + 4);
        S2_WAIT(C, 32); S2_STEP(C, c + 2); if (c + 5 < 128) S2_LOAD(C, c + 5);
    }
    S2_WAIT(A, 0); S2_STEP(A, 126); S2_WAIT(B, 0); S2_STEP(B, 127);
#undef S2_GLD
#undef S2_LOAD
#undef S2_WAIT
#undef S2_STEP
}
DI void rwkv_chunk_stage3(KArgs A, const Frame& F, int item) {
    const int b = item >> 10, h = (item >> 7) & 7, c = item & 127, lane = F.lane, fr = lane & 15, fq = lane >> 4;
    const size_t t0 = (size_t)b * SEQ + 64 * c;
    const unsigned char* ck = A->ws + WS_CK + (size_t)item * CK_STRIDE;
    float* Yo = (CHUNK_Y_TO_Z ? (float*)(A->ws + WS_Z) : (float*)(A->ws + WS_RW) + 7 * RWB) + t0 * GW + 64 * h;
    bf16x8 s0f[4][2], uf[4][2];
#pragma unroll
    for (int tv = 0; tv < 4; ++tv) { const unsigned char* rs = ck + CK_S0 + (16 * tv + fr) * 128 + 16 * fq; s0f[tv][0] = as_frag(ld16(rs)); s0f[tv][1] = as_frag(ld16(rs + 64)); }
#pragma unroll
    for (int tv = 0; tv < 4; ++tv) { f32x4 u[4];
#pragma unroll
        for (int tt = 0; tt < 4; ++tt) { const unsigned char* rw = ck + CK_WT + (16 * tt + fr) * 128 + 16 * fq;
            f32x4 d = {0.f, 0.f, 0.f, 0.f}; d = MFMA16(as_frag(ld16(rw)), s0f[tv][0], d); d = MFMA16(as_frag(ld16(rw + 64)), s0f[tv][1], d);
            const v2u u0 = ld8(ck + CK_U0T + (16 * tv + fr) * 128 + (16 * tt + 4 * fq) * 2);
            u[tt] = d + (f32x4){bf_lo(u0.x), bf_hi(u0.x), bf_lo(u0.y), bf_hi(u0.y)}; }
#pragma unroll
        for (int s = 0; s < 2; ++s) uf[tv][s] = as_frag((v4u){cvt_pk_safe(u[2 * s][0], u[2 * s][1]), cvt_pk_safe(u[2 * s][2], u[2 * s][3]), cvt_pk_safe(u[2 * s + 1][0], u[2 * s + 1][1]), cvt_pk_safe(u[2 * s + 1][2], u[2 * s + 1][3])}); }
#pragma unroll 1
    for (int tt = 0; tt < 4; ++tt) {
        const unsigned char* rr = ck + CK_RT + (16 * tt + fr) * 128 + 16 * fq; const bf16x8 fr0 = as_frag(ld16(rr)), fr1 = as_frag(ld16(rr + 64));
        f32x4 arb[4], ark[4];
#pragma unroll
        for (int tj = 0; tj < 4; ++tj) { arb[tj] = (f32x4){0.f, 0.f, 0.f, 0.f}; ark[tj] = arb[tj];
            if (tj <= tt) { const unsigned char* rb = ck + CK_BT + (16 * tj + fr) * 128 + 16 * fq; const unsigned char* rk = ck + CK_KT + (16 * tj + fr) * 128 + 16 * fq;
                f32x4 db = {0.f, 0.f, 0.f, 0.f}, dk = db;
                db = MFMA16(as_frag(ld16(rb)), fr0, db); db = MFMA16(as_frag(ld16(rb + 64)), fr1, db); dk = MFMA16(as_frag(ld16(rk)), fr0, dk); dk = MFMA16(as_frag(ld16(rk + 64)), fr1, dk);
                if (tj == tt) {
#pragma unroll
                    for (int i = 0; i < 4; ++i) { const bool keep = (4 * fq + i) <= fr; db[i] = keep ? db[i] : 0.f; dk[i] = keep ? dk[i] : 0.f; } }
                arb[tj] = db; ark[tj] = dk; } }
        f32x4 y[4] = {{0.f, 0.f, 0.f, 0.f}, {0.f, 0.f, 0.f, 0.f}, {0.f, 0.f, 0.f, 0.f}, {0.f, 0.f, 0.f, 0.f}};
#pragma unroll
        for (int s = 0; s < 2; ++s) { if (2 * s <= tt) {
            const bf16x8 fb = as_frag((v4u){cvt_pk_safe(arb[2 * s][0], arb[2 * s][1]), cvt_pk_safe(arb[2 * s][2], arb[2 * s][3]), cvt_pk_safe(arb[2 * s + 1][0], arb[2 * s + 1][1]), cvt_pk_safe(arb[2 * s + 1][2], arb[2 * s + 1][3])});
            const bf16x8 fk = as_frag((v4u){cvt_pk_safe(ark[2 * s][0], ark[2 * s][1]), cvt_pk_safe(ark[2 * s][2], ark[2 * s][3]), cvt_pk_safe(ark[2 * s + 1][0], ark[2 * s + 1][1]), cvt_pk_safe(ark[2 * s + 1][2], ark[2 * s + 1][3])});
#pragma unroll
            for (int tv = 0; tv < 4; ++tv) { const unsigned char* rv = ck + CK_VT + (16 * tv + fr) * 128 + 64 * s + 8 * fq; const v2u va = ld8(rv), vb = ld8(rv + 32);
                y[tv] = MFMA16(fb, uf[tv][s], y[tv]); y[tv] = MFMA16(fk, as_frag((v4u){va.x, va.y, vb.x, vb.y}), y[tv]); } } }
#pragma unroll
        for (int tv = 0; tv < 4; ++tv) { y[tv] = MFMA16(fr0, s0f[tv][0], y[tv]); y[tv] = MFMA16(fr1, s0f[tv][1], y[tv]);
#pragma unroll
            for (int i = 0; i < 4; ++i) Yo[(size_t)(16 * tt + 4 * fq + i) * GW + 16 * tv + fr] = y[tv][i]; }
    }
}

DI void rwkv_post_part(KArgs A, const Frame& F, int l, int blk0, int nblk) {
    const float* RW = (const float*)(A->ws + WS_RW); const f32x4* SC = (const f32x4*)(A->ws + WS_RWSC); bf16* Y = (bf16*)(A->ws + WS_YCAT);
    const int gw = (F.blk - blk0) * NWAVES + F.wave, NGW = nblk * NWAVES, c = 8 * F.lane, h = F.lane >> 3;
    const f32x4 g0 = *(const GAS f32x4*)(A->in[I_GNG] + l * GW + c), g1 = *(const GAS f32x4*)(A->in[I_GNG] + l * GW + c + 4), b0 = *(const GAS f32x4*)(A->in[I_GNB] + l * GW + c), b1 = *(const GAS f32x4*)(A->in[I_GNB] + l * GW + c + 4);
    for (int t = gw; t < T; t += NGW) { const size_t o = (size_t)t * GW + c;
        const float* ysrc = (CK_SEL_MASK && ((((t & (SEQ - 1)) >> 6) & CK_SEL_MASK) == CK_SEL_VAL)) ? (const float*)(A->ws + WS_Z) : RW + 7 * RWB;
        const f32x4 y0 = *(const GAS f32x4*)(ysrc + o), y1 = *(const GAS f32x4*)(ysrc + o + 4);
        const v4u vv8 = *(const GAS v4u*)((const bf16*)(RW + 5 * RWB) + o), gg8 = *(const GAS v4u*)((const bf16*)(RW + 6 * RWB) + o);
        const f32x4 v0 = {bf_lo(vv8.x), bf_hi(vv8.x), bf_lo(vv8.y), bf_hi(vv8.y)}, v1 = {bf_lo(vv8.z), bf_hi(vv8.z), bf_lo(vv8.w), bf_hi(vv8.w)},
                    q0 = {bf_lo(gg8.x), bf_hi(gg8.x), bf_lo(gg8.y), bf_hi(gg8.y)}, q1 = {bf_lo(gg8.z), bf_hi(gg8.z), bf_lo(gg8.w), bf_hi(gg8.w)};
        const float rkr = SC[(size_t)t * 8 + h].z;
        float s = (y0.x + y0.y) + (y0.z + y0.w) + (y1.x + y1.y) + (y1.z + y1.w);
        s += __shfl_xor(s, 1); s += __shfl_xor(s, 2); s += __shfl_xor(s, 4);
        const float mean = s * (1.f / 64.f); const f32x4 d0 = y0 - mean, d1 = y1 - mean;
        float s2 = (d0.x * d0.x + d0.y * d0.y) + (d0.z * d0.z + d0.w * d0.w) + (d1.x * d1.x + d1.y * d1.y) + (d1.z * d1.z + d1.w * d1.w);
        s2 += __shfl_xor(s2, 1); s2 += __shfl_xor(s2, 2); s2 += __shfl_xor(s2, 4);
        const float rstd = 1.f / sqrtf(s2 * (1.f / 64.f) + GN_EPS);
        const f32x4 r0 = (d0 * rstd * g0 + b0 + v0 * rkr) * q0, r1 = (d1 * rstd * g1 + b1 + v1 * rkr) * q1;
        v4u ov; ov.x = cvt_pk_bf16(r0.x, r0.y); ov.y = cvt_pk_bf16(r0.z, r0.w); ov.z = cvt_pk_bf16(r1.x, r1.y); ov.w = cvt_pk_bf16(r1.z, r1.w);
        *(GAS v4u*)(Y + (size_t)t * D + 512 + c) = ov; }
}

DI void phase_ln2(KArgs A, const Frame& F, int l) {
    if (l + 1 < DEPTH) mod_finalize(A, F, l + 1);
    LAS float* ms = (LAS float*)(F.lds + RING_OFF);
    stage_mod(A, ms + 4096, l, 3, 0.f, F.tid); stage_mod(A, ms, l, 4, 1.f, F.tid);
    for (int i = F.tid; i < D; i += NT) { ms[8192 + i] = A->in[I_LNG][(size_t)(l * 2 + 0) * D + i]; ms[8192 + D + i] = A->in[I_LNB][(size_t)(l * 2 + 0) * D + i]; }
    __syncthreads();
    const int gw = F.blk * NWAVES + F.wave, NGW = F.G * NWAVES;
    float* Z = (float*)(A->ws + WS_Z); bf16* H = (bf16*)(A->ws + WS_H);
    for (int row0 = gw; row0 < T; row0 += 2 * NGW) { f32x4 v[2][8];
#pragma unroll
        for (int r = 0; r < 2; ++r) { const GAS f32x4* zr = (const GAS f32x4*)(Z + (size_t)(row0 + r * NGW) * D) + F.lane;
#pragma unroll
            for (int j = 0; j < 8; ++j) v[r][j] = zr[64 * j]; }
#pragma unroll
        for (int r = 0; r < 2; ++r) { const int row = row0 + r * NGW, b = row >> 13; GAS f32x4* zr = (GAS f32x4*)(Z + (size_t)row * D) + F.lane;
            float mean, rstd; row_stats(v[r], mean, rstd);
#pragma unroll
            for (int j = 0; j < 8; ++j) { const int c = 4 * (F.lane + 64 * j); v[r][j] = (v[r][j] - mean) * rstd * *(const LAS f32x4*)(ms + 8192 + c) + *(const LAS f32x4*)(ms + 8192 + D + c); zr[64 * j] = v[r][j]; }
            ada_store(v[r], ms + b * 2048, ms + 4096 + b * 2048, H + (size_t)row * D, nullptr, F.lane); } }
    __syncthreads();
}
DI void phase_router(KArgs A, const Frame& F, int l) {
    LAS int* cnt = (LAS int*)(F.lds + RING_OFF);
    LAS float* lg = (LAS float*)(F.lds + RING_OFF + 1024);
    if (F.tid < 32) cnt[F.tid] = 0;
    __syncthreads();
    const bf16* H = (const bf16*)(A->ws + WS_H); const bf16* HL = (const bf16*)(A->ws + WS_HLO);
    const bf16* Wh = (const bf16*)(A->ws + WS_ROUT); const bf16* Wl = Wh + 48 * 2048;
    const int lane = F.lane, fr = lane & 15, fq = lane >> 4;
    for (int grp = F.blk * 4 + F.wave; F.wave < 4 && grp < T / 16; grp += F.G * 4) {
        const int t0 = grp * 16;
        f32x4 acc[3] = {{0.f, 0.f, 0.f, 0.f}, {0.f, 0.f, 0.f, 0.f}, {0.f, 0.f, 0.f, 0.f}};
        const bf16* hp = H + (size_t)(t0 + fr) * D + 8 * fq;
#pragma unroll 2
        for (int s = 0; s < 64; ++s) { const bf16x8 xh = as_frag(*(const GAS v4u*)(hp + 32 * s));
#pragma unroll
            for (int nt = 0; nt < 3; ++nt) { const size_t wo = (size_t)(16 * nt + fr) * D + 32 * s + 8 * fq;
                const bf16x8 wh = as_frag(*(const GAS v4u*)(Wh + wo)), wl = as_frag(*(const GAS v4u*)(Wl + wo));
                acc[nt] = MFMA16(wh, xh, acc[nt]); acc[nt] = MFMA16(wl, xh, acc[nt]); } }
        LAS float* my = lg + F.wave * (16 * 48);
#pragma unroll
        for (int nt = 0; nt < 3; ++nt)
#pragma unroll
            for (int i = 0; i < 4; ++i) my[fr * 48 + 16 * nt + 4 * fq + i] = acc[nt][i];
        LDS_WAIT();
        if (lane < 16) { const int t = t0 + lane; const LAS float* q = my + lane * 48;
            float gl[4]; int gi = 0; float gm = -3.4e38f;
#pragma unroll
            for (int j = 0; j < 4; ++j) { gl[j] = q[j] + A->in[I_RGB][l * 4 + j]; if (gl[j] > gm) { gm = gl[j]; gi = j; } }
            float gs = 0.f;
#pragma unroll
            for (int j = 0; j < 4; ++j) gs += __expf(gl[j] - gm);
            const float gval = 1.f / gs;
            float e1 = -3.4e38f, e2 = -3.4e38f; int i1 = 0, i2 = 0;
            for (int j = 0; j < 8; ++j) { const float v = q[4 + 8 * gi + j] + A->in[I_REB][l * 32 + 8 * gi + j];
                if (v > e1) { e2 = e1; i2 = i1; e1 = v; i1 = j; } else if (v > e2) { e2 = v; i2 = j; } }
            const float w2 = gval / (1.f + __expf(e1 - e2)), w1 = gval - w2;
            const int id1 = 8 * gi + i1, id2 = 8 * gi + i2;
            ((i32x2*)(A->ws + WS_MISC + MI_ROUTE_E))[t] = (i32x2){id1, id2};
            ((f32x2*)(A->ws + WS_MISC + MI_ROUTE_W))[t] = (f32x2){w1, w2};
            __hip_atomic_fetch_add(&cnt[id1], 1, __ATOMIC_RELAXED, __HIP_MEMORY_SCOPE_WORKGROUP); __hip_atomic_fetch_add(&cnt[id2], 1, __ATOMIC_RELAXED, __HIP_MEMORY_SCOPE_WORKGROUP); }
        LDS_WAIT();
    }
    __syncthreads();
    if (F.tid < 32) ((int*)(A->ws + WS_MISC + MI_COUNTS))[F.blk * 32 + F.tid] = cnt[F.tid];
    __syncthreads();
}
DI void phase_dispatch(KArgs A, const Frame& F) {
    LAS int* tot = (LAS int*)(F.lds + RING_OFF);
    LAS int* pre = tot + 32; LAS int* pst = tot + 64; LAS int* part = tot + 96; LAS int* ids = part + 16 * 64; LAS int* dst = ids + 128;
    const int* counts = (const int*)(A->ws + WS_MISC + MI_COUNTS);
    { const int e = F.tid & 31, pt = F.tid >> 5; int s = 0, sp = 0;
      for (int k = 0; k < 16; ++k) { const int bb = pt * 16 + k; if (bb < F.G) { const int c = counts[bb * 32 + e]; s += c; if (bb < F.blk) sp += c; } }
      part[pt * 64 + e] = s; part[pt * 64 + 32 + e] = sp; }
    __syncthreads();
    if (F.tid < 32) { int s = 0, sp = 0; for (int k = 0; k < 16; ++k) { s += part[k * 64 + F.tid]; sp += part[k * 64 + 32 + F.tid]; } tot[F.tid] = s; pre[F.tid] = sp; }
    if (F.tid >= 64 && F.tid < 64 + 64) { const int tk = F.tid - 64; const i32x2 e = ((const i32x2*)(A->ws + WS_MISC + MI_ROUTE_E))[F.blk * 64 + tk]; ids[2 * tk] = e.x; ids[2 * tk + 1] = e.y; }
    __syncthreads();
    if (F.tid == 0) { int s = 0; for (int e = 0; e < 32; ++e) { pst[e] = s; s += (tot[e] + 255) & ~255; }
        if (F.blk == 0) { int* te = (int*)(A->ws + WS_MISC + MI_TILEE); int tl = 0; for (int e = 0; e < 32; ++e) { const int n = (tot[e] + 255) >> 8; for (int k = 0; k < n; ++k) te[tl++] = e; } te[MAXTILES] = tl; } }
    __syncthreads();
    if (F.tid < 32) { int run = pst[F.tid] + pre[F.tid]; for (int a = 0; a < 128; ++a) if (ids[a] == F.tid) dst[a] = run++; }
    __syncthreads();
    if (F.tid < 64) { const int t = F.blk * 64 + F.tid; ((i32x2*)(A->ws + WS_MISC + MI_DEST))[t] = (i32x2){dst[2 * F.tid], dst[2 * F.tid + 1]};
        const f32x2 w = ((const f32x2*)(A->ws + WS_MISC + MI_ROUTE_W))[t]; float* rw = (float*)(A->ws + WS_MISC + MI_ROWW); rw[dst[2 * F.tid]] = w.x; rw[dst[2 * F.tid + 1]] = w.y; }
    const bf16* H = (const bf16*)(A->ws + WS_H); bf16* XB = (bf16*)(A->ws + WS_XB);
    for (int a = (F.tid >> 8); a < 128; a += 2) { const int t = F.blk * 64 + (a >> 1), c = (F.tid & 255) * 8;
        *(GAS v4u*)(XB + (size_t)dst[a] * D + c) = *(const GAS v4u*)(H + (size_t)t * D + c); }
    __syncthreads();
}
DI void phase_ln3(KArgs A, const Frame& F, int l, float* xout) {
    LAS float* ms = (LAS float*)(F.lds + RING_OFF);
    const bool next = (l + 1 < DEPTH);
    stage_mod(A, ms, l, 5, 1.f, F.tid);
    if (next) { stage_mod(A, ms + 4096, l + 1, 1, 1.f, F.tid); stage_mod(A, ms + 8192, l + 1, 0, 0.f, F.tid); }
    for (int i = F.tid; i < D; i += NT) { ms[12288 + i] = A->in[I_LNG][(size_t)(l * 2 + 1) * D + i]; ms[12288 + D + i] = A->in[I_LNB][(size_t)(l * 2 + 1) * D + i]; }
    __syncthreads();
    const int gw = F.blk * NWAVES + F.wave, NGW = F.G * NWAVES;
    const float* Z = (const float*)(A->ws + WS_Z); const bf16* YR = (const bf16*)(A->ws + WS_YR); bf16* H = (bf16*)(A->ws + WS_H);
    const i32x2* dest = (const i32x2*)(A->ws + WS_MISC + MI_DEST);
    for (int row0 = gw; row0 < T; row0 += 2 * NGW) { f32x4 v[2][8];
        const i32x2 d0 = dest[row0], d1 = dest[row0 + NGW];
#pragma unroll
        for (int r = 0; r < 2; ++r) { const GAS f32x4* zr = (const GAS f32x4*)(Z + (size_t)(row0 + r * NGW) * D) + F.lane;
#pragma unroll
            for (int j = 0; j < 8; ++j) v[r][j] = zr[64 * j]; }
#pragma unroll
        for (int r = 0; r < 2; ++r) { const int row = row0 + r * NGW, b = row >> 13; const i32x2 d = r ? d1 : d0;
            const GAS v2u* y0 = (const GAS v2u*)(YR + (size_t)d.x * D) + F.lane; const GAS v2u* y1 = (const GAS v2u*)(YR + (size_t)d.y * D) + F.lane;
            v2u ya[8], yb[8];
#pragma unroll
            for (int j = 0; j < 8; ++j) { ya[j] = y0[64 * j]; yb[j] = y1[64 * j]; }
            __builtin_amdgcn_sched_barrier(0);
#pragma unroll
            for (int j = 0; j < 8; ++j) { const int c = 4 * (F.lane + 64 * j); const v2u a = ya[j], q = yb[j]; const f32x4 gt = *(const LAS f32x4*)(ms + b * 2048 + c);
                const f32x4 ym = {bf_lo(a.x) + bf_lo(q.x), bf_hi(a.x) + bf_hi(q.x), bf_lo(a.y) + bf_lo(q.y), bf_hi(a.y) + bf_hi(q.y)};
                v[r][j] = v[r][j] * ALPHA + gt * ym; }
            float mean, rstd; row_stats(v[r], mean, rstd);
            GAS f32x4* xo = (GAS f32x4*)(xout + (size_t)row * D) + F.lane;
#pragma unroll
            for (int j = 0; j < 8; ++j) { const int c = 4 * (F.lane + 64 * j); v[r][j] = (v[r][j] - mean) * rstd * *(const LAS f32x4*)(ms + 12288 + c) + *(const LAS f32x4*)(ms + 12288 + D + c); xo[64 * j] = v[r][j]; }
            if (next) ada_store(v[r], ms + 4096 + b * 2048, ms + 8192 + b * 2048, H + (size_t)row * D, nullptr, F.lane);
            __builtin_amdgcn_sched_barrier(0); } }
    __syncthreads();
}

constexpr int NPH = 15;
#ifdef ONLY_PHASE
#define IN(k) ((((k) % NPH) == ONLY_PHASE) && lo <= (k) && (k) < hi)
#else
#define IN(k) (lo <= (k) && (k) < hi)
#endif
#ifndef REPMASK
#define REPMASK 0
#endif
#ifndef BARREP
#define BARREP 1
#endif
#define REP4A 1
#define REP4B 1
#define REP_S2 1
#define REP_PREP 1
#define REP_S5A 1
#define REP_S5C 1
#define REP_CONV 1
#define REP_ATT 1
#define REP_ST1 1
#define NREP(k) (1 + ((REPMASK >> (k)) & 1))
#define SEAM(k) do { if (IN(k) && IN((k) + 1)) { for (int br_ = 0; br_ < BARREP; ++br_) xcd_barrier(bar); } } while (0)
template <int l> DI void run_layer(KArgs A0, LAS unsigned char* lds, const XcdBarrier& bar, const int lo, const int hi) {
    KArgs A = A0; Frame F;
    {
        constexpr int p0 = l * NPH;

        for (int rep_ = 0; rep_ < NREP(0); ++rep_) { A = launder(A0); F = mkframe(lds); if (IN(p0 + 0) && l == 0) phase_wprep_a(A, F, l, F.blk * NWAVES + F.wave, F.G * NWAVES);
        if (NREP(0) > 1) __syncthreads(); } SEAM(p0 + 0);
        for (int rep_ = 0; rep_ < NREP(1); ++rep_) { A = launder(A0); F = mkframe(lds); if (IN(p0 + 1) && l == 0) phase_ln_in(A, F, l);
        if (NREP(1) > 1) __syncthreads(); } SEAM(p0 + 1);
        for (int rep_ = 0; rep_ < NREP(2); ++rep_) { A = launder(A0); F = mkframe(lds); if (IN(p0 + 2)) { pg8::Gemm g{(const bf16*)(A->ws + WS_H), (const bf16*)(A->ws + ws_win(l)), D}; pg8::StaticOrder S; S.init(T, NINP, F.G, F.blk);
            EpiP E{(bf16*)(A->ws + WS_P), NINP}; pg8::gemm_phase<EpiP, pg8::StaticOrder, true, true>(F.lds + RING_OFF, g, S, E); }
        if (NREP(2) > 1) __syncthreads(); } SEAM(p0 + 2);
        for (int rep_ = 0; rep_ < NREP(3); ++rep_) { A = launder(A0); F = mkframe(lds); if (IN(p0 + 3)) { for (int q_ = 0; q_ < REP_PREP; ++q_) rwkv_prep_part(A, F, l, 0, F.G); for (int q_ = 0; q_ < REP_S5A; ++q_) s5_pass<false>(A, F, l, F.blk * NWAVES + F.wave, F.G * NWAVES); }
        if (NREP(3) > 1) __syncthreads(); } SEAM(p0 + 3);
        for (int rep_ = 0; rep_ < NREP(4); ++rep_) { A = launder(A0); F = mkframe(lds); if (IN(p0 + 4)) {
            if (F.blk < 8) s5_carry(A, F, l, 0);
            for (int q_ = 0; q_ < REP_ATT; ++q_) attn_part(A, F, l, 0, F.G, 0, 256);
            __syncthreads();
            { const int item = F.blk * NWAVES + F.wave; for (int q_ = 0; q_ < REP_ST1; ++q_) if (CKEN & 1) if (item < 2048) rwkv_chunk_stage1(A, F, item, (LAS float*)(F.lds + RING_OFF + F.wave * 16384)); } }
        if (NREP(4) > 1) __syncthreads(); } SEAM(p0 + 4);
        for (int rep_ = 0; rep_ < NREP(5); ++rep_) { A = launder(A0); F = mkframe(lds); if (IN(p0 + 5)) {
            if (F.blk < S2WG) { for (int r2_ = 0; r2_ < REP_S2; ++r2_) if (F.wave < 4) rwkv_chunk_stage2(A, F, F.blk, F.wave); }
            else if (CHUNK_Y_TO_Z && F.blk < 72) rwkv_scan(A, F, F.blk - 8);
            else { constexpr int B0 = S2WG; const int nb = F.G - B0;
                if (F.wave < 4) { const int cw = (F.blk - B0) * 4 + F.wave, NCW = nb * 4;
                    for (int q_ = 0; q_ < REP_S5C; ++q_) s5_pass<true>(A, F, l, cw, NCW); for (int q_ = 0; q_ < REP_CONV; ++q_) conv_part(A, F, l, cw, NCW);
                    if (l + 1 < DEPTH) phase_wprep_a(A, F, l + 1, cw, NCW, 2); }
                else { const int mw = (F.blk - B0) * 4 + F.wave - 4, NMW = nb * 4;
                    for (int r4_ = 0; r4_ < REP4B; ++r4_) phase_wprep_b(A, F, l, mw, NMW);
                    if (l + 1 < DEPTH) phase_wprep_a(A, F, l + 1, mw, NMW, 1); } } }
        if (NREP(5) > 1) __syncthreads(); } SEAM(p0 + 5);
        for (int rep_ = 0; rep_ < NREP(6); ++rep_) { A = launder(A0); F = mkframe(lds); if (IN(p0 + 6)) {
            const int item = F.blk * NWAVES + F.wave; if (item < 2048) rwkv_chunk_stage3(A, F, item); }
        if (NREP(6) > 1) __syncthreads(); } SEAM(p0 + 6);
        for (int rep_ = 0; rep_ < NREP(7); ++rep_) { A = launder(A0); F = mkframe(lds); if (IN(p0 + 7)) {
            constexpr int GLUWG = 64;
            if (F.blk < GLUWG) { pg8::Gemm g{(const bf16*)(A->ws + WS_YS), (const bf16*)(A->ws + WS_GLU), 512}; pg8::StaticOrder S; S.init(T, 512, GLUWG, F.blk);
                EpiGlu E{(const bf16*)(A->ws + WS_YS), (bf16*)(A->ws + WS_YCAT), A->in[I_GLUB] + l * GW}; pg8::gemm_phase<EpiGlu, pg8::StaticOrder, true, true>(F.lds + RING_OFF, g, S, E); }
            else rwkv_post_part(A, F, l, GLUWG, F.G - GLUWG); }
        if (NREP(7) > 1) __syncthreads(); } SEAM(p0 + 7);
        for (int rep_ = 0; rep_ < NREP(8); ++rep_) { A = launder(A0); F = mkframe(lds); if (IN(p0 + 8)) { LAS float* g1p = (LAS float*)(F.lds + XTRA_OFF); stage_mod(A, g1p, l, 2, 1.f, F.tid); __syncthreads();
            pg8::Gemm g{(const bf16*)(A->ws + WS_YCAT), (const bf16*)(A->ws + WS_WOUT), D}; pg8::StaticOrder S; S.init(T, D, F.G, F.blk);
            const float* xin = (l == 0) ? A->in[I_X] : (const float*)A->out; EpiZ E{xin, (float*)(A->ws + WS_Z), g1p}; pg8::gemm_phase<EpiZ, pg8::StaticOrder, true, true>(F.lds + RING_OFF, g, S, E); }
        if (NREP(8) > 1) __syncthreads(); } SEAM(p0 + 8);
        for (int rep_ = 0; rep_ < NREP(9); ++rep_) { A = launder(A0); F = mkframe(lds); if (IN(p0 + 9)) phase_ln2(A, F, l);
        if (NREP(9) > 1) __syncthreads(); } SEAM(p0 + 9);
        for (int rep_ = 0; rep_ < NREP(10); ++rep_) { A = launder(A0); F = mkframe(lds); if (IN(p0 + 10)) phase_router(A, F, l);
        if (NREP(10) > 1) __syncthreads(); } SEAM(p0 + 10);
        for (int rep_ = 0; rep_ < NREP(11); ++rep_) { A = launder(A0); F = mkframe(lds); if (IN(p0 + 11)) phase_dispatch(A, F);
        if (NREP(11) > 1) __syncthreads(); } SEAM(p0 + 11);
        for (int rep_ = 0; rep_ < NREP(12); ++rep_) { A = launder(A0); F = mkframe(lds); if (IN(p0 + 12)) { const int* te = (const int*)(A->ws + WS_MISC + MI_TILEE); pg8::Gemm g{(const bf16*)(A->ws + WS_XB), (const bf16*)(A->ws + WS_W13), D};
            pg8::GroupedOrder S{te[MAXTILES], 4, F.G, F.blk, te}; EpiMoeA E{(bf16*)(A->ws + WS_HMID)}; pg8::gemm_phase<EpiMoeA, pg8::GroupedOrder, true, true>(F.lds + RING_OFF, g, S, E); }
        if (NREP(12) > 1) __syncthreads(); } SEAM(p0 + 12);
        for (int rep_ = 0; rep_ < NREP(13); ++rep_) { A = launder(A0); F = mkframe(lds); if (IN(p0 + 13)) { const int* te = (const int*)(A->ws + WS_MISC + MI_TILEE); pg8::Gemm g{(const bf16*)(A->ws + WS_HMID), (const bf16*)(A->ws + WS_W2), DEXP};
            pg8::GroupedOrder S{te[MAXTILES], 8, F.G, F.blk, te}; EpiMoeB E{(bf16*)(A->ws + WS_YR), (const float*)(A->ws + WS_MISC + MI_ROWW)}; pg8::gemm_phase<EpiMoeB, pg8::GroupedOrder, true, true>(F.lds + RING_OFF, g, S, E); }
        if (NREP(13) > 1) __syncthreads(); } SEAM(p0 + 13);
        for (int rep_ = 0; rep_ < NREP(14); ++rep_) { A = launder(A0); F = mkframe(lds); if (IN(p0 + 14)) phase_ln3(A, F, l, A->out);
        if (NREP(14) > 1) __syncthreads(); } SEAM(p0 + 14);
    }
}
__global__ void __launch_bounds__(NT, 2) hybrid_fwd(Args Aval) {
    KArgs A0 = (KArgs)__builtin_amdgcn_kernarg_segment_ptr(); KArgs A = A0;
    extern __shared__ __attribute__((aligned(16))) unsigned char lds[];
    Frame F;
    F.lds = (LAS unsigned char*)lds;
    F.tid = threadIdx.x; F.lane = F.tid & 63; F.wave = __builtin_amdgcn_readfirstlane(F.tid >> 6);
    F.G = gridDim.x; F.blk = blockIdx.x;
    volatile LAS unsigned* MISC = (volatile LAS unsigned*)(F.lds + MISC_OFF);
    for (int u = F.tid; u < 1024 / 4; u += NT) ((LAS unsigned*)(F.lds + LDSCTL_OFF))[u] = 0u;
    __syncthreads();
    XcdBarrier bar = xcd_barrier_post((unsigned*)(A->ws + WS_CTL) + CW_BAR, MISC + 8);
    const int lo = A->ph_lo, hi = A->ph_hi;
    run_layer<0>(A0, (LAS unsigned char*)lds, bar, lo, hi);
    run_layer<1>(A0, (LAS unsigned char*)lds, bar, lo, hi);
}

#ifndef N_LAUNCH_MODE
#define N_LAUNCH_MODE 1
#endif
extern "C" void kernel_launch(void* const* d_in, const int* in_sizes, int n_in, void* d_out, int out_size, void* d_ws, size_t ws_size, hipStream_t stream) {
    static int grid = 0;
    if (grid == 0) {
        if (n_in != 39 || out_size != T * D || ws_size < WS_END) { fprintf(stderr, "kernel_launch: unexpected shapes (n_in %d, out %d, ws %zu)\n", n_in, out_size, ws_size); grid = -1; return; }
        int dev = 0, cus = 0, per_cu = 0;
        if (hipGetDevice(&dev) != hipSuccess || hipDeviceGetAttribute(&cus, hipDeviceAttributeMultiprocessorCount, dev) != hipSuccess) { grid = -1; return; }
        if (hipFuncSetAttribute((const void*)hybrid_fwd, hipFuncAttributeMaxDynamicSharedMemorySize, LDS_BYTES) != hipSuccess) { fprintf(stderr, "kernel_launch: hipFuncSetAttribute failed\n"); grid = -1; return; }
        if (hipOccupancyMaxActiveBlocksPerMultiprocessor(&per_cu, (const void*)hybrid_fwd, NT, LDS_BYTES) != hipSuccess || per_cu < 1) fprintf(stderr, "kernel_launch: occupancy query says %d\n", per_cu);
        (void)hipGetLastError();
        grid = cus;
        if (grid != 256) { fprintf(stderr, "kernel_launch: %d CUs; this kernel is built for 256\n", grid); grid = -1; return; }
    }
    if (grid < 0) return;
    Args a{};
    for (int i = 0; i < 39; ++i) a.in[i] = (const float*)d_in[i];
    a.out = (float*)d_out; a.ws = (unsigned char*)d_ws;
#if N_LAUNCH_MODE == 1
    (void)hipMemsetAsync((char*)d_ws + WS_CTL, 0, CTL_ZERO_BYTES, stream);
    a.ph_lo = 0; a.ph_hi = DEPTH * NPH;
    hipLaunchKernelGGL(hybrid_fwd, dim3(grid), dim3(NT), LDS_BYTES, stream, a);
#else
    for (int ph = 0; ph < DEPTH * NPH; ++ph) {
        if (ph == 1 * NPH + 1) continue;
        (void)hipMemsetAsync((char*)d_ws + WS_CTL, 0, CTL_ZERO_BYTES, stream);
        a.ph_lo = ph; a.ph_hi = ph + 1;
        hipLaunchKernelGGL(hybrid_fwd, dim3(grid), dim3(NT), LDS_BYTES, stream, a);
    }
#endif
}
```

Measured before the change: 3.595 ms.

## Move S5 chunk pass to MFMA, drop Z store, widen RWKV stage2 split

Replaces the scalar S5 first pass with an MFMA version that uses precomputed lambda powers and a split hi/lo bf16 copy of the B matrix, both built during weight prep. phase_ln2 no longer writes the normalized residual Z. It saves per-row mean and rstd instead, and phase_ln3 redoes the layer norm from those. RWKV chunk stage2 is spread over 32 blocks with 2 waves each instead of 16 blocks with 4, and stage1 flushes its packed bt/kt every 8 steps to cut register pressure. Thread and wave ids are now derived from mbcnt plus a wave index passed in, which lowers VGPR use. The bf16 hi/lo split adds small precision risk to the S5 path.

```diff
diff --git a/kernel.hip b/kernel.hip
--- a/kernel.hip
+++ b/kernel.hip
@@ -40,8 +40,8 @@
 };
 __device__ __forceinline__ unsigned cvt_pk_bf16(float lo, float hi) { unsigned r; asm volatile("s_nop 0\n\tv_cvt_pk_bf16_f32 %0, %1, %2" : "=v"(r) : "v"(lo), "v"(hi)); return r; }
 template <class Epi, class Sched, bool ALIGN_EPI = false, bool SP2 = false>
-__device__ __forceinline__ void gemm_phase(PG8_LAS unsigned char* lds, const Gemm g, const Sched& S, const Epi& E) {
-    int tid_ = threadIdx.x; asm volatile("" : "+v"(tid_));
+__device__ __forceinline__ void gemm_phase(PG8_LAS unsigned char* lds, const Gemm g, const Sched& S, const Epi& E, int wv) {
+    int tid_ = (wv << 6) | (int)__builtin_amdgcn_mbcnt_hi(~0u, __builtin_amdgcn_mbcnt_lo(~0u, 0u)); asm volatile("" : "+v"(tid_));
     const int tid = tid_, wid = __builtin_amdgcn_readfirstlane(tid >> 6), lane = tid & 63, wr = wid >> 2, wc = wid & 3, fr = lane & 15, fq = lane >> 4;
     const int K = g.K, nt = K / BK;
     unsigned voffA[2], voffB[2];
@@ -205,6 +205,9 @@
 constexpr size_t MI_ROUTE_W = 256 * 1024;
 constexpr size_t MI_DEST = 384 * 1024;
 constexpr size_t MI_ROWW = 512 * 1024;
+constexpr size_t MI_S5POW = 1280 * 1024;
+constexpr size_t MI_S5BBF = MI_S5POW + 320 * 1024;
+constexpr size_t MI_STATS = 1024 * 1024;
 constexpr size_t S5C_LAM = 0;
 constexpr size_t S5C_BB = 32 * 1024;
 constexpr size_t S5C_CP = 32 * 1024 + 256 * 1024;
@@ -265,9 +268,9 @@
 __device__ __forceinline__ unsigned xb_xcc_id() { return (unsigned)__builtin_amdgcn_s_getreg((3 << 11) | 20) & 0xFu; }
 #define XB_SPIN(cond, bar) do { unsigned _sp = 0; while (cond) { __builtin_amdgcn_s_sleep(1); \
     if ((++_sp & 255u) == 0u) { if (xb_ld(&(bar)[XB_TMO])) break; if (_sp > XB_SPIN_CAP) { atomicAdd(&(bar)[XB_TMO], 1u); break; } } } } while (0)
-struct XcdBarrier { unsigned* bar; unsigned x; volatile LAS unsigned* st; };
+struct XcdBarrier { unsigned* bar; unsigned x; volatile LAS unsigned* st; int wv; };
 __device__ __forceinline__ XcdBarrier xcd_barrier_post(unsigned* bar, volatile LAS unsigned* st) {
-    XcdBarrier b; b.bar = bar; b.x = xb_xcc_id(); b.st = st;
+    XcdBarrier b; b.bar = bar; b.x = xb_xcc_id(); b.st = st; b.wv = __builtin_amdgcn_readfirstlane((int)threadIdx.x >> 6);
     if (threadIdx.x == 0) (void)xb_add(&bar[XB_XCNT(b.x)], 1u);
     return b;
 }
@@ -287,7 +290,7 @@
 __device__ __forceinline__ void xcd_barrier(const XcdBarrier& b) {
     asm volatile("s_waitcnt vmcnt(0)" ::: "memory");
     __syncthreads();
-    if (threadIdx.x == 0) {
+    if (b.wv == 0 && __builtin_amdgcn_mbcnt_hi(~0u, __builtin_amdgcn_mbcnt_lo(~0u, 0u)) == 0u) {
         unsigned* bar = b.bar;
         __builtin_amdgcn_s_waitcnt(0);
         unsigned nloc = b.st[0], nx = b.st[1];
@@ -323,8 +326,8 @@
 enum { I_X = 0, I_C, I_WADA, I_BADA, I_LNG, I_LNB, I_WIN, I_WOUT, I_CONVW, I_MU, I_W0, I_W2, I_A0, I_A2, I_G2, I_KK, I_KA, I_RK, I_GNG, I_GNB,
        I_SINKS, I_RELB, I_LRE, I_LIM, I_LOGDT, I_BRE, I_BIM, I_CRE, I_CIM, I_S5D, I_GLUW, I_GLUB, I_RGW, I_RGB, I_REW, I_REB, I_MW1, I_MW3, I_MW2 };
 
-DI Frame mkframe(LAS unsigned char* lds) {
-    Frame F; int t = threadIdx.x; asm volatile("" : "+v"(t)); int g = gridDim.x, b = blockIdx.x; asm volatile("" : "+s"(g), "+s"(b));
+DI Frame mkframe(LAS unsigned char* lds, int wv) {
+    Frame F; int w_ = wv; asm volatile("" : "+s"(w_)); int t = (w_ << 6) | (int)__builtin_amdgcn_mbcnt_hi(~0u, __builtin_amdgcn_mbcnt_lo(~0u, 0u)); asm volatile("" : "+v"(t)); int g = gridDim.x, b = blockIdx.x; asm volatile("" : "+s"(g), "+s"(b));
     F.lds = lds; F.tid = t; F.lane = t & 63; F.wave = __builtin_amdgcn_readfirstlane(t >> 6); F.G = g; F.blk = b; return F;
 }
 DI float mod_val(KArgs A, int l, int b, int col) {
@@ -384,8 +387,21 @@
           const float den = lr * lr + li * li, zr = ((ar - 1.f) * lr + ai * li) / den, zi = (ai * lr - (ar - 1.f) * li) / den;
           float* bb = (float*)(sc + S5C_BB) + (size_t)i * 32;
           const float* br = A->in[I_BRE] + ((size_t)l * 2048 + i) * 16; const float* bi = A->in[I_BIM] + ((size_t)l * 2048 + i) * 16;
-#pragma unroll
-          for (int c = 0; c < 16; ++c) { bb[c] = zr * br[c] - zi * bi[c]; bb[16 + c] = zr * bi[c] + zi * br[c]; } }
+          float bbv[32];
+#pragma unroll
+          for (int c = 0; c < 16; ++c) { bbv[c] = zr * br[c] - zi * bi[c]; bbv[16 + c] = zr * bi[c] + zi * br[c]; bb[c] = bbv[c]; bb[16 + c] = bbv[16 + c]; }
+          { f32x2* pw = (f32x2*)(A->ws + WS_MISC + MI_S5POW) + (size_t)i * 17; float qr = 1.f, qi = 0.f;
+#pragma unroll 1
+            for (int e = 0; e <= 16; ++e) { pw[e] = (f32x2){qr, qi}; const float nr = qr * ar - qi * ai, ni = qr * ai + qi * ar; qr = nr; qi = ni; } }
+          { v2u* bfp = (v2u*)(A->ws + WS_MISC + MI_S5BBF); const int p = i & 63, nt = p >> 4, frl = p & 15;
+#pragma unroll
+            for (int ri = 0; ri < 2; ++ri)
+#pragma unroll
+                for (int q4 = 0; q4 < 4; ++q4) { const float* v = bbv + 16 * ri + 4 * q4;
+                    const unsigned h0 = cvt_pk_bf16(v[0], v[1]), h1 = cvt_pk_bf16(v[2], v[3]);
+                    const unsigned l0 = cvt_pk_bf16(v[0] - bf_lo(h0), v[1] - bf_hi(h0)), l1 = cvt_pk_bf16(v[2] - bf_lo(h1), v[3] - bf_hi(h1));
+                    const size_t ix = ((size_t)((g * 4 + nt) * 2 + ri) * 2) * 64 + q4 * 16 + frl;
+                    bfp[ix] = (v2u){h0, h1}; bfp[ix + 64] = (v2u){l0, l1}; } } }
       bf16* cp = (bf16*)(sc + S5C_CP);
       for (int i = gt; i < 32 * 16 * 128; i += NGT) { const int k = i & 127, gc = i >> 7, p = k >> 1;
           const float v = (k & 1) ? -A->in[I_CIM][((size_t)l * 512 + gc) * 64 + p] : A->in[I_CRE][((size_t)l * 512 + gc) * 64 + p];
@@ -785,6 +801,43 @@
         }
         if (!FINAL) E[(size_t)item * 64 + lane] = (f32x2){xr, xi};
     }
+}
+typedef short bf16x4 __attribute__((ext_vector_type(4)));
+DI void s5_pass1_mfma(KArgs A, const Frame& F, int l) {
+    const bf16* P = (const bf16*)(A->ws + WS_P); f32x2* E = (f32x2*)(A->ws + WS_S5E);
+    const f32x2* pw = (const f32x2*)(A->ws + WS_MISC + MI_S5POW); const v2u* bfp = (const v2u*)(A->ws + WS_MISC + MI_S5BBF);
+    const int lane = F.lane, fr = lane & 15, fq = lane >> 4, gwv = F.blk * NWAVES + F.wave;
+    if (gwv >= 2048) return;
+    const int b = gwv >> 10, g = (gwv >> 5) & 31, cq = gwv & 31;
+    const int t0 = b * SEQ + 256 * cq;
+    bf16x4 uf[16];
+#pragma unroll
+    for (int tl = 0; tl < 16; ++tl) uf[tl] = __builtin_bit_cast(bf16x4, *(const GAS v2u*)(P + (size_t)(t0 + 16 * tl + fr) * NINP + S5_OFF + 16 * g + 4 * fq));
+#pragma unroll 1
+    for (int nt = 0; nt < 4; ++nt) {
+        const f32x2* pp = pw + (size_t)(g * 64 + 16 * nt + fr) * 17;
+        f32x2 w[4];
+#pragma unroll
+        for (int i = 0; i < 4; ++i) w[i] = pp[15 - 4 * fq - i];
+        const f32x2 L16 = pp[16];
+        bf16x4 bf[2][2];
+#pragma unroll
+        for (int ri = 0; ri < 2; ++ri)
+#pragma unroll
+            for (int hl = 0; hl < 2; ++hl) bf[ri][hl] = __builtin_bit_cast(bf16x4, bfp[((size_t)((g * 4 + nt) * 2 + ri) * 2 + hl) * 64 + lane]);
+#pragma unroll
+        for (int k = 0; k < 4; ++k) { float ar_ = 0.f, ai_ = 0.f;
+#pragma unroll
+            for (int tl = 0; tl < 4; ++tl) { f32x4 dr = {0.f, 0.f, 0.f, 0.f}, di = dr;
+                dr = __builtin_amdgcn_mfma_f32_16x16x16bf16_1k(uf[4 * k + tl], bf[0][0], dr, 0, 0, 0); dr = __builtin_amdgcn_mfma_f32_16x16x16bf16_1k(uf[4 * k + tl], bf[0][1], dr, 0, 0, 0);
+                di = __builtin_amdgcn_mfma_f32_16x16x16bf16_1k(uf[4 * k + tl], bf[1][0], di, 0, 0, 0); di = __builtin_amdgcn_mfma_f32_16x16x16bf16_1k(uf[4 * k + tl], bf[1][1], di, 0, 0, 0);
+                float sr = ar_ * L16.x - ai_ * L16.y, si = ar_ * L16.y + ai_ * L16.x;
+#pragma unroll
+                for (int i = 0; i < 4; ++i) { sr += w[i].x * dr[i] - w[i].y * di[i]; si += w[i].x * di[i] + w[i].y * dr[i]; }
+                ar_ = sr; ai_ = si; }
+            ar_ += __shfl_xor(ar_, 16); ar_ += __shfl_xor(ar_, 32); ai_ += __shfl_xor(ai_, 16); ai_ += __shfl_xor(ai_, 32);
+            const size_t item = ((size_t)(b * 32 + g) << 7) + 4 * cq + k;
+            if (fq == 0) E[item * 64 + 16 * nt + fr] = (f32x2){ar_, ai_}; } }
 }
 DI void s5_carry(KArgs A, const Frame& F, int l, int blk0) {
     const int i = (F.blk - blk0) * NT + F.tid; if (i < 0 || i >= BATCH * 32 * 64) return;
@@ -861,7 +914,7 @@
 #undef SCAN_STEP
 }
 #define CKEN 7
-constexpr int S2WG = 16;
+constexpr int S2WG = 32;
 #define CK_SEL_MASK 0
 #define CK_SEL_VAL 0
 #ifndef CHUNK_Y_TO_Z
@@ -886,7 +939,7 @@
     const bf16* pal = (const bf16*)(RW + 0 * RWB) + t0 * GW + 64 * h + lane; const bf16* pwr = (const bf16*)(RW + 2 * RWB) + t0 * GW + 64 * h + lane;
     const bf16* pkp = (const bf16*)(RW + 3 * RWB) + t0 * GW + 64 * h + lane; const bf16* pbe = (const bf16*)(RW + 4 * RWB) + t0 * GW + 64 * h + lane;
     const bf16* pvv = (const bf16*)(RW + 5 * RWB) + t0 * GW + 64 * h + lane;
-    unsigned btp[32], ktp[32];
+    unsigned btp[4], ktp[4];
     float P = 1.f;
     {
         unsigned short* oAT = (unsigned short*)(ck + CK_S0) + lane; unsigned short* oBT = (unsigned short*)(ck + CK_BT) + lane; unsigned short* oKT = (unsigned short*)(ck + CK_KT) + lane; unsigned short* oRT = (unsigned short*)(ck + CK_RT) + lane;
@@ -898,13 +951,12 @@
             const float at = al * Pm, bt = be * Pi, kt = kp * Pi, rt = wr * Pm;
             atf[t * 64 + lane] = at;
             oAT[t * 64] = bfbits(at); oBT[t * 64] = bfbits(bt); oKT[t * 64] = bfbits(kt); oRT[t * 64] = bfbits(rt);
-            if (t & 1) { btp[t >> 1] = cvt_pk_safe(pb, bt); ktp[t >> 1] = cvt_pk_safe(pk, kt); } else { pb = bt; pk = kt; }
+            if (t & 1) { btp[(t >> 1) & 3] = cvt_pk_safe(pb, bt); ktp[(t >> 1) & 3] = cvt_pk_safe(pk, kt);
+                if ((t & 7) == 7) { *(GAS v4u*)(ck + CK_BTT + lane * 128 + 16 * (t >> 3)) = (v4u){btp[0], btp[1], btp[2], btp[3]}; *(GAS v4u*)(ck + CK_KTT + lane * 128 + 16 * (t >> 3)) = (v4u){ktp[0], ktp[1], ktp[2], ktp[3]}; } }
+            else { pb = bt; pk = kt; }
             if ((t & 15) == 15) __builtin_amdgcn_sched_barrier(0);
         }
         *(GAS float*)((float*)(ck + CK_PC) + lane) = P;
-#pragma unroll
-        for (int q = 0; q < 8; ++q) { *(GAS v4u*)(ck + CK_BTT + lane * 128 + 16 * q) = (v4u){btp[4 * q], btp[4 * q + 1], btp[4 * q + 2], btp[4 * q + 3]};
-            *(GAS v4u*)(ck + CK_KTT + lane * 128 + 16 * q) = (v4u){ktp[4 * q], ktp[4 * q + 1], ktp[4 * q + 2], ktp[4 * q + 3]}; }
     }
     __builtin_amdgcn_sched_barrier(0);
     {
@@ -1112,10 +1164,11 @@
 #pragma unroll
             for (int j = 0; j < 8; ++j) v[r][j] = zr[64 * j]; }
 #pragma unroll
-        for (int r = 0; r < 2; ++r) { const int row = row0 + r * NGW, b = row >> 13; GAS f32x4* zr = (GAS f32x4*)(Z + (size_t)row * D) + F.lane;
+        for (int r = 0; r < 2; ++r) { const int row = row0 + r * NGW, b = row >> 13;
             float mean, rstd; row_stats(v[r], mean, rstd);
-#pragma unroll
-            for (int j = 0; j < 8; ++j) { const int c = 4 * (F.lane + 64 * j); v[r][j] = (v[r][j] - mean) * rstd * *(const LAS f32x4*)(ms + 8192 + c) + *(const LAS f32x4*)(ms + 8192 + D + c); zr[64 * j] = v[r][j]; }
+            if (F.lane == 0) ((f32x2*)(A->ws + WS_MISC + MI_STATS))[row] = (f32x2){mean, rstd};
+#pragma unroll
+            for (int j = 0; j < 8; ++j) { const int c = 4 * (F.lane + 64 * j); v[r][j] = (v[r][j] - mean) * rstd * *(const LAS f32x4*)(ms + 8192 + c) + *(const LAS f32x4*)(ms + 8192 + D + c); }
             ada_store(v[r], ms + b * 2048, ms + 4096 + b * 2048, H + (size_t)row * D, nullptr, F.lane); } }
     __syncthreads();
 }
@@ -1193,9 +1246,11 @@
     const bool next = (l + 1 < DEPTH);
     stage_mod(A, ms, l, 5, 1.f, F.tid);
     if (next) { stage_mod(A, ms + 4096, l + 1, 1, 1.f, F.tid); stage_mod(A, ms + 8192, l + 1, 0, 0.f, F.tid); }
-    for (int i = F.tid; i < D; i += NT) { ms[12288 + i] = A->in[I_LNG][(size_t)(l * 2 + 1) * D + i]; ms[12288 + D + i] = A->in[I_LNB][(size_t)(l * 2 + 1) * D + i]; }
+    for (int i = F.tid; i < D; i += NT) { ms[12288 + i] = A->in[I_LNG][(size_t)(l * 2 + 1) * D + i]; ms[12288 + D + i] = A->in[I_LNB][(size_t)(l * 2 + 1) * D + i];
+        ms[16384 + i] = A->in[I_LNG][(size_t)(l * 2 + 0) * D + i]; ms[16384 + D + i] = A->in[I_LNB][(size_t)(l * 2 + 0) * D + i]; }
     __syncthreads();
     const int gw = F.blk * NWAVES + F.wave, NGW = F.G * NWAVES;
+    const f32x2* stats = (const f32x2*)(A->ws + WS_MISC + MI_STATS);
     const float* Z = (const float*)(A->ws + WS_Z); const bf16* YR = (const bf16*)(A->ws + WS_YR); bf16* H = (bf16*)(A->ws + WS_H);
     const i32x2* dest = (const i32x2*)(A->ws + WS_MISC + MI_DEST);
     for (int row0 = gw; row0 < T; row0 += 2 * NGW) { f32x4 v[2][8];
@@ -1205,7 +1260,7 @@
 #pragma unroll
             for (int j = 0; j < 8; ++j) v[r][j] = zr[64 * j]; }
 #pragma unroll
-        for (int r = 0; r < 2; ++r) { const int row = row0 + r * NGW, b = row >> 13; const i32x2 d = r ? d1 : d0;
+        for (int r = 0; r < 2; ++r) { const int row = row0 + r * NGW, b = row >> 13; const i32x2 d = r ? d1 : d0; const f32x2 st = stats[row];
             const GAS v2u* y0 = (const GAS v2u*)(YR + (size_t)d.x * D) + F.lane; const GAS v2u* y1 = (const GAS v2u*)(YR + (size_t)d.y * D) + F.lane;
             v2u ya[8], yb[8];
 #pragma unroll
@@ -1214,7 +1269,8 @@
 #pragma unroll
             for (int j = 0; j < 8; ++j) { const int c = 4 * (F.lane + 64 * j); const v2u a = ya[j], q = yb[j]; const f32x4 gt = *(const LAS f32x4*)(ms + b * 2048 + c);
                 const f32x4 ym = {bf_lo(a.x) + bf_lo(q.x), bf_hi(a.x) + bf_hi(q.x), bf_lo(a.y) + bf_lo(q.y), bf_hi(a.y) + bf_hi(q.y)};
-                v[r][j] = v[r][j] * ALPHA + gt * ym; }
+                const f32x4 x1 = (v[r][j] - st.x) * st.y * *(const LAS f32x4*)(ms + 16384 + c) + *(const LAS f32x4*)(ms + 16384 + D + c);
+                v[r][j] = x1 * ALPHA + gt * ym; }
             float mean, rstd; row_stats(v[r], mean, rstd);
             GAS f32x4* xo = (GAS f32x4*)(xout + (size_t)row * D) + F.lane;
 #pragma unroll
@@ -1247,28 +1303,28 @@
 #define REP_ST1 1
 #define NREP(k) (1 + ((REPMASK >> (k)) & 1))
 #define SEAM(k) do { if (IN(k) && IN((k) + 1)) { for (int br_ = 0; br_ < BARREP; ++br_) xcd_barrier(bar); } } while (0)
-template <int l> DI void run_layer(KArgs A0, LAS unsigned char* lds, const XcdBarrier& bar, const int lo, const int hi) {
+template <int l> DI void run_layer(KArgs A0, LAS unsigned char* lds, const XcdBarrier& bar, const int lo, const int hi, const int wv) {
     KArgs A = A0; Frame F;
     {
         constexpr int p0 = l * NPH;
 
-        for (int rep_ = 0; rep_ < NREP(0); ++rep_) { A = launder(A0); F = mkframe(lds); if (IN(p0 + 0) && l == 0) phase_wprep_a(A, F, l, F.blk * NWAVES + F.wave, F.G * NWAVES);
+        for (int rep_ = 0; rep_ < NREP(0); ++rep_) { A = launder(A0); F = mkframe(lds, wv); if (IN(p0 + 0) && l == 0) phase_wprep_a(A, F, l, F.blk * NWAVES + F.wave, F.G * NWAVES);
         if (NREP(0) > 1) __syncthreads(); } SEAM(p0 + 0);
-        for (int rep_ = 0; rep_ < NREP(1); ++rep_) { A = launder(A0); F = mkframe(lds); if (IN(p0 + 1) && l == 0) phase_ln_in(A, F, l);
+        for (int rep_ = 0; rep_ < NREP(1); ++rep_) { A = launder(A0); F = mkframe(lds, wv); if (IN(p0 + 1) && l == 0) phase_ln_in(A, F, l);
         if (NREP(1) > 1) __syncthreads(); } SEAM(p0 + 1);
-        for (int rep_ = 0; rep_ < NREP(2); ++rep_) { A = launder(A0); F = mkframe(lds); if (IN(p0 + 2)) { pg8::Gemm g{(const bf16*)(A->ws + WS_H), (const bf16*)(A->ws + ws_win(l)), D}; pg8::StaticOrder S; S.init(T, NINP, F.G, F.blk);
-            EpiP E{(bf16*)(A->ws + WS_P), NINP}; pg8::gemm_phase<EpiP, pg8::StaticOrder, true, true>(F.lds + RING_OFF, g, S, E); }
+        for (int rep_ = 0; rep_ < NREP(2); ++rep_) { A = launder(A0); F = mkframe(lds, wv); if (IN(p0 + 2)) { pg8::Gemm g{(const bf16*)(A->ws + WS_H), (const bf16*)(A->ws + ws_win(l)), D}; pg8::StaticOrder S; S.init(T, NINP, F.G, F.blk);
+            EpiP E{(bf16*)(A->ws + WS_P), NINP}; pg8::gemm_phase<EpiP, pg8::StaticOrder, true, true>(F.lds + RING_OFF, g, S, E, F.wave); }
         if (NREP(2) > 1) __syncthreads(); } SEAM(p0 + 2);
-        for (int rep_ = 0; rep_ < NREP(3); ++rep_) { A = launder(A0); F = mkframe(lds); if (IN(p0 + 3)) { for (int q_ = 0; q_ < REP_PREP; ++q_) rwkv_prep_part(A, F, l, 0, F.G); for (int q_ = 0; q_ < REP_S5A; ++q_) s5_pass<false>(A, F, l, F.blk * NWAVES + F.wave, F.G * NWAVES); }
+        for (int rep_ = 0; rep_ < NREP(3); ++rep_) { A = launder(A0); F = mkframe(lds, wv); if (IN(p0 + 3)) { for (int q_ = 0; q_ < REP_S5A; ++q_) s5_pass1_mfma(A, F, l); for (int q_ = 0; q_ < REP_PREP; ++q_) rwkv_prep_part(A, F, l, 0, F.G); }
         if (NREP(3) > 1) __syncthreads(); } SEAM(p0 + 3);
-        for (int rep_ = 0; rep_ < NREP(4); ++rep_) { A = launder(A0); F = mkframe(lds); if (IN(p0 + 4)) {
+        for (int rep_ = 0; rep_ < NREP(4); ++rep_) { A = launder(A0); F = mkframe(lds, wv); if (IN(p0 + 4)) {
             if (F.blk < 8) s5_carry(A, F, l, 0);
             for (int q_ = 0; q_ < REP_ATT; ++q_) attn_part(A, F, l, 0, F.G, 0, 256);
             __syncthreads();
             { const int item = F.blk * NWAVES + F.wave; for (int q_ = 0; q_ < REP_ST1; ++q_) if (CKEN & 1) if (item < 2048) rwkv_chunk_stage1(A, F, item, (LAS float*)(F.lds + RING_OFF + F.wave * 16384)); } }
         if (NREP(4) > 1) __syncthreads(); } SEAM(p0 + 4);
-        for (int rep_ = 0; rep_ < NREP(5); ++rep_) { A = launder(A0); F = mkframe(lds); if (IN(p0 + 5)) {
-            if (F.blk < S2WG) { for (int r2_ = 0; r2_ < REP_S2; ++r2_) if (F.wave < 4) rwkv_chunk_stage2(A, F, F.blk, F.wave); }
+        for (int rep_ = 0; rep_ < NREP(5); ++rep_) { A = launder(A0); F = mkframe(lds, wv); if (IN(p0 + 5)) {
+            if (F.blk < S2WG) { for (int r2_ = 0; r2_ < REP_S2; ++r2_) if (F.wave < 2) rwkv_chunk_stage2(A, F, F.blk >> 1, 2 * (F.blk & 1) + F.wave); }
             else if (CHUNK_Y_TO_Z && F.blk < 72) rwkv_scan(A, F, F.blk - 8);
             else { constexpr int B0 = S2WG; const int nb = F.G - B0;
                 if (F.wave < 4) { const int cw = (F.blk - B0) * 4 + F.wave, NCW = nb * 4;
@@ -1278,32 +1334,32 @@
                     for (int r4_ = 0; r4_ < REP4B; ++r4_) phase_wprep_b(A, F, l, mw, NMW);
                     if (l + 1 < DEPTH) phase_wprep_a(A, F, l + 1, mw, NMW, 1); } } }
         if (NREP(5) > 1) __syncthreads(); } SEAM(p0 + 5);
-        for (int rep_ = 0; rep_ < NREP(6); ++rep_) { A = launder(A0); F = mkframe(lds); if (IN(p0 + 6)) {
+        for (int rep_ = 0; rep_ < NREP(6); ++rep_) { A = launder(A0); F = mkframe(lds, wv); if (IN(p0 + 6)) {
             const int item = F.blk * NWAVES + F.wave; if (item < 2048) rwkv_chunk_stage3(A, F, item); }
         if (NREP(6) > 1) __syncthreads(); } SEAM(p0 + 6);
-        for (int rep_ = 0; rep_ < NREP(7); ++rep_) { A = launder(A0); F = mkframe(lds); if (IN(p0 + 7)) {
+        for (int rep_ = 0; rep_ < NREP(7); ++rep_) { A = launder(A0); F = mkframe(lds, wv); if (IN(p0 + 7)) {
             constexpr int GLUWG = 64;
             if (F.blk < GLUWG) { pg8::Gemm g{(const bf16*)(A->ws + WS_YS), (const bf16*)(A->ws + WS_GLU), 512}; pg8::StaticOrder S; S.init(T, 512, GLUWG, F.blk);
-                EpiGlu E{(const bf16*)(A->ws + WS_YS), (bf16*)(A->ws + WS_YCAT), A->in[I_GLUB] + l * GW}; pg8::gemm_phase<EpiGlu, pg8::StaticOrder, true, true>(F.lds + RING_OFF, g, S, E); }
+                EpiGlu E{(const bf16*)(A->ws + WS_YS), (bf16*)(A->ws + WS_YCAT), A->in[I_GLUB] + l * GW}; pg8::gemm_phase<EpiGlu, pg8::StaticOrder, true, true>(F.lds + RING_OFF, g, S, E, F.wave); }
             else rwkv_post_part(A, F, l, GLUWG, F.G - GLUWG); }
         if (NREP(7) > 1) __syncthreads(); } SEAM(p0 + 7);
-        for (int rep_ = 0; rep_ < NREP(8); ++rep_) { A = launder(A0); F = mkframe(lds); if (IN(p0 + 8)) { LAS float* g1p = (LAS float*)(F.lds + XTRA_OFF); stage_mod(A, g1p, l, 2, 1.f, F.tid); __syncthreads();
+        for (int rep_ = 0; rep_ < NREP(8); ++rep_) { A = launder(A0); F = mkframe(lds, wv); if (IN(p0 + 8)) { LAS float* g1p = (LAS float*)(F.lds + XTRA_OFF); stage_mod(A, g1p, l, 2, 1.f, F.tid); __syncthreads();
             pg8::Gemm g{(const bf16*)(A->ws + WS_YCAT), (const bf16*)(A->ws + WS_WOUT), D}; pg8::StaticOrder S; S.init(T, D, F.G, F.blk);
-            const float* xin = (l == 0) ? A->in[I_X] : (const float*)A->out; EpiZ E{xin, (float*)(A->ws + WS_Z), g1p}; pg8::gemm_phase<EpiZ, pg8::StaticOrder, true, true>(F.lds + RING_OFF, g, S, E); }
+            const float* xin = (l == 0) ? A->in[I_X] : (const float*)A->out; EpiZ E{xin, (float*)(A->ws + WS_Z), g1p}; pg8::gemm_phase<EpiZ, pg8::StaticOrder, true, true>(F.lds + RING_OFF, g, S, E, F.wave); }
         if (NREP(8) > 1) __syncthreads(); } SEAM(p0 + 8);
-        for (int rep_ = 0; rep_ < NREP(9); ++rep_) { A = launder(A0); F = mkframe(lds); if (IN(p0 + 9)) phase_ln2(A, F, l);
+        for (int rep_ = 0; rep_ < NREP(9); ++rep_) { A = launder(A0); F = mkframe(lds, wv); if (IN(p0 + 9)) phase_ln2(A, F, l);
         if (NREP(9) > 1) __syncthreads(); } SEAM(p0 + 9);
-        for (int rep_ = 0; rep_ < NREP(10); ++rep_) { A = launder(A0); F = mkframe(lds); if (IN(p0 + 10)) phase_router(A, F, l);
+        for (int rep_ = 0; rep_ < NREP(10); ++rep_) { A = launder(A0); F = mkframe(lds, wv); if (IN(p0 + 10)) phase_router(A, F, l);
         if (NREP(10) > 1) __syncthreads(); } SEAM(p0 + 10);
-        for (int rep_ = 0; rep_ < NREP(11); ++rep_) { A = launder(A0); F = mkframe(lds); if (IN(p0 + 11)) phase_dispatch(A, F);
+        for (int rep_ = 0; rep_ < NREP(11); ++rep_) { A = launder(A0); F = mkframe(lds, wv); if (IN(p0 + 11)) phase_dispatch(A, F);
         if (NREP(11) > 1) __syncthreads(); } SEAM(p0 + 11);
-        for (int rep_ = 0; rep_ < NREP(12); ++rep_) { A = launder(A0); F = mkframe(lds); if (IN(p0 + 12)) { const int* te = (const int*)(A->ws + WS_MISC + MI_TILEE); pg8::Gemm g{(const bf16*)(A->ws + WS_XB), (const bf16*)(A->ws + WS_W13), D};
-            pg8::GroupedOrder S{te[MAXTILES], 4, F.G, F.blk, te}; EpiMoeA E{(bf16*)(A->ws + WS_HMID)}; pg8::gemm_phase<EpiMoeA, pg8::GroupedOrder, true, true>(F.lds + RING_OFF, g, S, E); }
+        for (int rep_ = 0; rep_ < NREP(12); ++rep_) { A = launder(A0); F = mkframe(lds, wv); if (IN(p0 + 12)) { const int* te = (const int*)(A->ws + WS_MISC + MI_TILEE); pg8::Gemm g{(const bf16*)(A->ws + WS_XB), (const bf16*)(A->ws + WS_W13), D};
+            pg8::GroupedOrder S{te[MAXTILES], 4, F.G, F.blk, te}; EpiMoeA E{(bf16*)(A->ws + WS_HMID)}; pg8::gemm_phase<EpiMoeA, pg8::GroupedOrder, true, true>(F.lds + RING_OFF, g, S, E, F.wave); }
         if (NREP(12) > 1) __syncthreads(); } SEAM(p0 + 12);
-        for (int rep_ = 0; rep_ < NREP(13); ++rep_) { A = launder(A0); F = mkframe(lds); if (IN(p0 + 13)) { const int* te = (const int*)(A->ws + WS_MISC + MI_TILEE); pg8::Gemm g{(const bf16*)(A->ws + WS_HMID), (const bf16*)(A->ws + WS_W2), DEXP};
-            pg8::GroupedOrder S{te[MAXTILES], 8, F.G, F.blk, te}; EpiMoeB E{(bf16*)(A->ws + WS_YR), (const float*)(A->ws + WS_MISC + MI_ROWW)}; pg8::gemm_phase<EpiMoeB, pg8::GroupedOrder, true, true>(F.lds + RING_OFF, g, S, E); }
+        for (int rep_ = 0; rep_ < NREP(13); ++rep_) { A = launder(A0); F = mkframe(lds, wv); if (IN(p0 + 13)) { const int* te = (const int*)(A->ws + WS_MISC + MI_TILEE); pg8::Gemm g{(const bf16*)(A->ws + WS_HMID), (const bf16*)(A->ws + WS_W2), DEXP};
+            pg8::GroupedOrder S{te[MAXTILES], 8, F.G, F.blk, te}; EpiMoeB E{(bf16*)(A->ws + WS_YR), (const float*)(A->ws + WS_MISC + MI_ROWW)}; pg8::gemm_phase<EpiMoeB, pg8::GroupedOrder, true, true>(F.lds + RING_OFF, g, S, E, F.wave); }
         if (NREP(13) > 1) __syncthreads(); } SEAM(p0 + 13);
-        for (int rep_ = 0; rep_ < NREP(14); ++rep_) { A = launder(A0); F = mkframe(lds); if (IN(p0 + 14)) phase_ln3(A, F, l, A->out);
+        for (int rep_ = 0; rep_ < NREP(14); ++rep_) { A = launder(A0); F = mkframe(lds, wv); if (IN(p0 + 14)) phase_ln3(A, F, l, A->out);
         if (NREP(14) > 1) __syncthreads(); } SEAM(p0 + 14);
     }
 }
@@ -1319,8 +1375,9 @@
     __syncthreads();
     XcdBarrier bar = xcd_barrier_post((unsigned*)(A->ws + WS_CTL) + CW_BAR, MISC + 8);
     const int lo = A->ph_lo, hi = A->ph_hi;
-    run_layer<0>(A0, (LAS unsigned char*)lds, bar, lo, hi);
-    run_layer<1>(A0, (LAS unsigned char*)lds, bar, lo, hi);
+    const int wv = F.wave;
+    run_layer<0>(A0, (LAS unsigned char*)lds, bar, lo, hi, wv);
+    run_layer<1>(A0, (LAS unsigned char*)lds, bar, lo, hi, wv);
 }
 
 #ifndef N_LAUNCH_MODE
```

Measured after the change: 3.406 ms. -5.3%, faster.
